# Kernel tuning notes

Measured on AMD Instinct MI355X. Metric: run time of the kernel, lower is better.

## Reference

```python
"""One inference step of a hybrid gated-branch decoder (DEPTH trunk layers, shared weights for both request groups).

Each layer: h = RMSNorm(x); ONE combined input projection h @ w_in whose columns are partitioned into
  branch A  gated linear attention (GLA): q,k (4 heads x 128), v (4 x 256), SiLU gate path (1024), low-rank decay input (16)
  branch B  dilated sliding-window softmax attention: 3 head groups x 4 heads x 128 for q,k,v with (window, dilation)
            (128,1), (512,4), (2048,16); keys gathered by stride; the groups' outputs for head slot j are combined
            weighted by their softmax denominators (softmax over per-group log-sum-exp); SiLU gate path (512)
  branch C  cross-attention into 256 memory tokens (4 heads x 128) plus SiLU gate path (512)
  merge gates: 3 x D_MODEL per-channel sigmoid gates
Each branch output times SiLU(gate path) is projected to D_MODEL, the three are merged by their sigmoid gates, then one
output projection and a residual add. One final RMSNorm.

Inputs:
  x_prompt (BATCH, SEQ, D_MODEL)           positions 0..SEQ-1
  x_sample (DEC_BATCH, DEC_SEQ, D_MODEL)   positions PAST_LEN..PAST_LEN+DEC_SEQ-1
  mem_prompt (BATCH, 256, D_MODEL)
  state_gla (DEPTH, DEC_BATCH, 4, 128, 256)                     GLA recurrent matrix state
  cache_swa_w128 (DEPTH, DEC_BATCH, min(128, PAST_LEN), 2, 4, 128)   last rows of [k (rotary applied), v]
  cache_swa_w512 (DEPTH, DEC_BATCH, min(512, PAST_LEN), 2, 4, 128)
  cache_swa_w2048 (DEPTH, DEC_BATCH, min(2048, PAST_LEN), 2, 4, 128)
  cache_mem_kv (DEPTH, DEC_BATCH, 256, 2, 4, 128)                memory keys / values
  weights with a leading DEPTH axis (g_final has none)
Returns the tuple
  (y_prompt (BATCH, SEQ, D_MODEL), y_sample (DEC_BATCH, DEC_SEQ, D_MODEL),
   gla_prompt (DEPTH, BATCH, 4, 128, 256),
   swa_w128_prompt (DEPTH, BATCH, min(128, SEQ), 2, 4, 128), swa_w512_prompt (.., min(512, SEQ), ..),
   swa_w2048_prompt (.., min(2048, SEQ), ..), mem_kv_prompt (DEPTH, BATCH, 256, 2, 4, 128),
   gla_sample (DEPTH, DEC_BATCH, 4, 128, 256),
   swa_w128_sample (DEPTH, DEC_BATCH, min(128, PAST_LEN), 2, 4, 128), swa_w512_sample, swa_w2048_sample)
"""
import jax, jax.numpy as jnp
from jax import lax
import numpy as np

D_MODEL = 2048
BATCH = 2
SEQ = 8192
DEPTH = 1
DEC_BATCH = 32
DEC_SEQ = 1
PAST_LEN = 16384

N_MEM = 256
EPS = 1e-6
ROPE_THETA = 10000.0
NEG = -1e30

GLA_HEADS = 4
GLA_DK = D_MODEL // 16
GLA_DV = D_MODEL // 8
GLA_RANK = 16
GLA_TAU = 16.0
GLA_CHUNK = 64
GLA_KW = GLA_HEADS * GLA_DK
GLA_VW = GLA_HEADS * GLA_DV

SWA_PATTERNS = ((128, 1), (512, 4), (2048, 16))
SWA_GROUPS = 3
SWA_HEADS = 4
SWA_HD = D_MODEL // 16
SWA_W = SWA_HEADS * SWA_HD
SWA_BLK = 128

MEM_HEADS = 4
MEM_HD = D_MODEL // 16
MEM_W = MEM_HEADS * MEM_HD

N_BRANCH = 3
IN_SIZES = (GLA_KW, GLA_KW, GLA_VW, GLA_VW, GLA_RANK,
            SWA_GROUPS * SWA_W, SWA_GROUPS * SWA_W, SWA_GROUPS * SWA_W, SWA_W,
            MEM_W, MEM_W, N_BRANCH * D_MODEL)
IN_TOTAL = 2 * GLA_KW + 2 * GLA_VW + GLA_RANK + 3 * SWA_GROUPS * SWA_W + SWA_W + 2 * MEM_W + N_BRANCH * D_MODEL


def _rmsnorm(x, g):
    xf = x.astype(jnp.float32)
    y = xf * lax.rsqrt(jnp.mean(xf * xf, axis=-1, keepdims=True) + EPS)
    return (y * g.astype(jnp.float32)).astype(x.dtype)


def _heads(t, n_heads, hd):
    return t.reshape(t.shape[0], t.shape[1], n_heads, hd)


def _rope(x, pos):
    half = x.shape[-1] // 2
    inv = ROPE_THETA ** (-jnp.arange(half, dtype=jnp.float32) / half)
    ang = pos.astype(jnp.float32)[:, None] * inv[None, :]
    cos = jnp.cos(ang)[None, :, None, :]
    sin = jnp.sin(ang)[None, :, None, :]
    xf = x.astype(jnp.float32)
    x1, x2 = xf[..., :half], xf[..., half:]
    return jnp.concatenate([x1 * cos - x2 * sin, x2 * cos + x1 * sin], axis=-1).astype(x.dtype)


def _gla(q, k, v, log_a, s0):
    """Per-token causal GLA recurrence S_t = diag(a_t) S_{t-1} + k_t^T v_t, o_t = q_t S_t, evaluated chunkwise.
    q, k, log_a: (B, L, H, DK); v: (B, L, H, DV); s0: (B, H, DK, DV). Returns o (B, L, H, DV) f32, S (B, H, DK, DV) f32."""
    B, L, H, DK = q.shape
    DV = v.shape[-1]
    C = min(GLA_CHUNK, L)
    Lp = -(-L // C) * C
    n = Lp // C
    padw = ((0, 0), (0, Lp - L), (0, 0), (0, 0))

    def chunks(t):
        t = jnp.pad(t.astype(jnp.float32), padw)
        return t.reshape(B, n, C, H, t.shape[-1]).transpose(1, 0, 3, 2, 4)

    qc = chunks(q) * (DK ** -0.5)
    kc, vc, ac = chunks(k), chunks(v), chunks(log_a)
    causal = jnp.tril(jnp.ones((C, C), dtype=bool))[:, :, None]

    def step(S, inp):
        qi, ki, vi, ai = inp
        b = jnp.cumsum(ai, axis=2)
        diff = b[:, :, :, None, :] - b[:, :, None, :, :]
        decay = jnp.exp(jnp.where(causal, diff, -jnp.inf))
        A = jnp.einsum('bhtk,bhsk,bhtsk->bhts', qi, ki, decay)
        o = jnp.einsum('bhts,bhsv->bhtv', A, vi) + jnp.einsum('bhtk,bhkv->bhtv', qi * jnp.exp(b), S)
        b_end = b[:, :, -1:, :]
        S_new = jnp.exp(b_end[:, :, 0, :])[..., None] * S + jnp.einsum('bhsk,bhsv->bhkv', ki * jnp.exp(b_end - b), vi)
        return S_new, o

    S, o = lax.scan(step, s0.astype(jnp.float32), (qc, kc, vc, ac))
    o = o.transpose(1, 0, 3, 2, 4).reshape(B, Lp, H, DV)[:, :L]
    return o, S


def _dilated_prompt(q, k, v, window, dil):
    """Causal dilated window attention: query t reads t - m*dil, m = 0..window//dil.
    Strided gather = reshape into dil residue subsequences, then banded 128-query blocks (previous + current key block).
    q, k, v: (B, S, H, E). Returns o (B, S, H, E) f32 and lse (B, S, H) f32."""
    B, S, H, E = q.shape
    n_keys = window // dil
    blk = SWA_BLK
    unit = dil * blk
    Sp = -(-S // unit) * unit
    nb = Sp // unit
    padw = ((0, 0), (0, Sp - S), (0, 0), (0, 0))

    def split(t):
        t = jnp.pad(t.astype(jnp.float32), padw)
        return t.reshape(B, nb * blk, dil, H, E).transpose(0, 2, 1, 3, 4).reshape(B, dil, nb, blk, H, E)

    def with_prev(t):
        prev = jnp.concatenate([jnp.zeros_like(t[:, :, :1]), t[:, :, :-1]], axis=2)
        return jnp.concatenate([prev, t], axis=3)

    qb = split(q) * (E ** -0.5)
    kk, vv = with_prev(split(k)), with_prev(split(v))
    s = jnp.einsum('brnqhe,brnkhe->brnhqk', qb, kk)
    qi = jnp.arange(blk)[:, None]
    ki = jnp.arange(2 * blk)[None, :]
    delta = blk + qi - ki
    band = (delta >= 0) & (delta <= n_keys)
    valid = band[None] & ((jnp.arange(nb)[:, None, None] > 0) | (ki[None] >= blk))
    s = jnp.where(valid[None, None, :, None], s, NEG)
    m = jnp.max(s, axis=-1, keepdims=True)
    p = jnp.exp(s - m)
    den = jnp.sum(p, axis=-1)
    o = jnp.einsum('brnhqk,brnkhe->brnqhe', p, vv) / den.transpose(0, 1, 2, 4, 3)[..., None]
    lse = (m[..., 0] + jnp.log(den)).transpose(0, 1, 2, 4, 3)
    o = o.reshape(B, dil, nb * blk, H, E).transpose(0, 2, 1, 3, 4).reshape(B, Sp, H, E)[:, :S]
    lse = lse.reshape(B, dil, nb * blk, H).transpose(0, 2, 1, 3).reshape(B, Sp, H)[:, :S]
    return o, lse


def _dilated_step(q, k_new, v_new, buf, window, dil):
    """Same attention for new tokens appended after a window buffer buf (DB, Lb, 2, H, E) of the last Lb rows.
    Returns o (DB, L, H, E) f32, lse (DB, L, H) f32, updated buffer (DB, Lb, 2, H, E)."""
    Lb = buf.shape[1]
    L, E = q.shape[1], q.shape[-1]
    n_keys = window // dil
    kv_all = jnp.concatenate([buf, jnp.stack([k_new, v_new], axis=2)], axis=1)
    idx = Lb + jnp.arange(L)[:, None] - dil * jnp.arange(n_keys + 1)[None, :]
    valid = idx >= 0
    g = kv_all[:, jnp.maximum(idx, 0)].astype(jnp.float32)
    s = jnp.einsum('blhe,blmhe->blhm', q.astype(jnp.float32) * (E ** -0.5), g[:, :, :, 0])
    s = jnp.where(valid[None, :, None, :], s, NEG)
    m = jnp.max(s, axis=-1, keepdims=True)
    p = jnp.exp(s - m)
    den = jnp.sum(p, axis=-1)
    o = jnp.einsum('blhm,blmhe->blhe', p, g[:, :, :, 1]) / den[..., None]
    lse = m[..., 0] + jnp.log(den)
    return o, lse, kv_all[:, L:]


def _mem_kv(mem, g_mem, w_mem_kv):
    kv = _rmsnorm(mem, g_mem) @ w_mem_kv
    return kv.reshape(mem.shape[0], mem.shape[1], 2, MEM_HEADS, MEM_HD)


def _layer(x, mem_kv, gla_s0, swa_bufs, pos0, g_norm, w_in, w_alpha2, b_alpha, g_gla_out,
           w_proj_a, w_proj_b, w_proj_c, w_out):
    nbat, L, _ = x.shape
    h = _rmsnorm(x, g_norm)
    z = h @ w_in
    cuts = [int(c) for c in np.cumsum(IN_SIZES)[:-1]]
    gq, gk, gv, gr, ga, sq, sk, sv, sr, mq, mr, gts = jnp.split(z, cuts, axis=-1)

    log_a = jax.nn.log_sigmoid((ga @ w_alpha2 + b_alpha).astype(jnp.float32)) / GLA_TAU
    o_a, gla_s = _gla(_heads(gq, GLA_HEADS, GLA_DK), _heads(gk, GLA_HEADS, GLA_DK),
                      _heads(gv, GLA_HEADS, GLA_DV), _heads(log_a, GLA_HEADS, GLA_DK), gla_s0)
    o_a = _rmsnorm(o_a, g_gla_out.reshape(GLA_HEADS, GLA_DV)).reshape(nbat, L, GLA_VW).astype(x.dtype)
    y_a = (o_a * jax.nn.silu(gr)) @ w_proj_a

    pos = pos0 + jnp.arange(L, dtype=jnp.int32)
    n_sh = SWA_GROUPS * SWA_HEADS
    q_b = _rope(_heads(sq, n_sh, SWA_HD), pos)
    k_b = _rope(_heads(sk, n_sh, SWA_HD), pos)
    v_b = _heads(sv, n_sh, SWA_HD)
    outs, lses, new_bufs = [], [], []
    for gi, (win, dil) in enumerate(SWA_PATTERNS):
        hsl = slice(gi * SWA_HEADS, (gi + 1) * SWA_HEADS)
        qg, kg, vg = q_b[:, :, hsl], k_b[:, :, hsl], v_b[:, :, hsl]
        if swa_bufs is None:
            o, lse = _dilated_prompt(qg, kg, vg, win, dil)
            buf = jnp.stack([kg, vg], axis=2)[:, L - min(win, L):]
        else:
            o, lse, buf = _dilated_step(qg, kg, vg, swa_bufs[gi], win, dil)
        outs.append(o)
        lses.append(lse)
        new_bufs.append(buf)
    w_grp = jax.nn.softmax(jnp.stack(lses, axis=0), axis=0)[..., None]
    o_b = jnp.sum(w_grp * jnp.stack(outs, axis=0), axis=0).reshape(nbat, L, SWA_W).astype(x.dtype)
    y_b = (o_b * jax.nn.silu(sr)) @ w_proj_b

    qm = _heads(mq, MEM_HEADS, MEM_HD).astype(jnp.float32) * (MEM_HD ** -0.5)
    sc = jnp.einsum('blhe,bmhe->bhlm', qm, mem_kv[:, :, 0].astype(jnp.float32))
    pm = jax.nn.softmax(sc, axis=-1)
    o_c = jnp.einsum('bhlm,bmhe->blhe', pm, mem_kv[:, :, 1].astype(jnp.float32)).reshape(nbat, L, MEM_W).astype(x.dtype)
    y_c = (o_c * jax.nn.silu(mr)) @ w_proj_c

    g_a, g_b, g_c = jnp.split(jax.nn.sigmoid(gts), N_BRANCH, axis=-1)
    x = x + (g_a * y_a + g_b * y_b + g_c * y_c) @ w_out
    return x, gla_s, new_bufs


def setup_inputs(seed: int = 0) -> dict:
    key = jax.random.key(seed)
    ks = jax.random.split(key, 24)

    def nrm(k, shape, scale):
        return jax.random.normal(k, shape, jnp.float32) * scale

    swa_len = [min(w, PAST_LEN) for w, _ in SWA_PATTERNS]
    return {
        "x_prompt": nrm(ks[0], (BATCH, SEQ, D_MODEL), 1.0),
        "x_sample": nrm(ks[1], (DEC_BATCH, DEC_SEQ, D_MODEL), 1.0),
        "mem_prompt": nrm(ks[2], (BATCH, N_MEM, D_MODEL), 1.0),
        "state_gla": nrm(ks[3], (DEPTH, DEC_BATCH, GLA_HEADS, GLA_DK, GLA_DV), 0.5),
        "cache_swa_w128": nrm(ks[4], (DEPTH, DEC_BATCH, swa_len[0], 2, SWA_HEADS, SWA_HD), 1.0),
        "cache_swa_w512": nrm(ks[5], (DEPTH, DEC_BATCH, swa_len[1], 2, SWA_HEADS, SWA_HD), 1.0),
        "cache_swa_w2048": nrm(ks[6], (DEPTH, DEC_BATCH, swa_len[2], 2, SWA_HEADS, SWA_HD), 1.0),
        "cache_mem_kv": nrm(ks[7], (DEPTH, DEC_BATCH, N_MEM, 2, MEM_HEADS, MEM_HD), 1.0),
        "g_norm": 1.0 + nrm(ks[8], (DEPTH, D_MODEL), 0.02),
        "w_in": nrm(ks[9], (DEPTH, D_MODEL, IN_TOTAL), D_MODEL ** -0.5),
        "w_alpha2": nrm(ks[10], (DEPTH, GLA_RANK, GLA_KW), GLA_RANK ** -0.5),
        "b_alpha": nrm(ks[11], (DEPTH, GLA_KW), 0.1),
        "g_gla_out": 1.0 + nrm(ks[12], (DEPTH, GLA_VW), 0.02),
        "g_mem": 1.0 + nrm(ks[13], (DEPTH, D_MODEL), 0.02),
        "w_mem_kv": nrm(ks[14], (DEPTH, D_MODEL, 2 * MEM_W), D_MODEL ** -0.5),
        "w_proj_a": nrm(ks[15], (DEPTH, GLA_VW, D_MODEL), GLA_VW ** -0.5),
        "w_proj_b": nrm(ks[16], (DEPTH, SWA_W, D_MODEL), SWA_W ** -0.5),
        "w_proj_c": nrm(ks[17], (DEPTH, MEM_W, D_MODEL), MEM_W ** -0.5),
        "w_out": nrm(ks[18], (DEPTH, D_MODEL, D_MODEL), D_MODEL ** -0.5),
        "g_final": 1.0 + nrm(ks[19], (D_MODEL,), 0.02),
    }


def reference(x_prompt, x_sample, mem_prompt, state_gla, cache_swa_w128, cache_swa_w512, cache_swa_w2048,
              cache_mem_kv, g_norm, w_in, w_alpha2, b_alpha, g_gla_out, g_mem, w_mem_kv, w_proj_a, w_proj_b,
              w_proj_c, w_out, g_final):
    hp, hs = x_prompt, x_sample
    gla_p, gla_s, mem_p = [], [], []
    swa_p = [[], [], []]
    swa_s = [[], [], []]
    for l in range(DEPTH):
        lw = (g_norm[l], w_in[l], w_alpha2[l], b_alpha[l], g_gla_out[l], w_proj_a[l], w_proj_b[l], w_proj_c[l], w_out[l])
        mkv_p = _mem_kv(mem_prompt, g_mem[l], w_mem_kv[l])
        s0 = jnp.zeros((hp.shape[0], GLA_HEADS, GLA_DK, GLA_DV), jnp.float32)
        hp, sp, bufs_p = _layer(hp, mkv_p, s0, None, 0, *lw)
        hs, ss, bufs_s = _layer(hs, cache_mem_kv[l], state_gla[l],
                                (cache_swa_w128[l], cache_swa_w512[l], cache_swa_w2048[l]), PAST_LEN, *lw)
        gla_p.append(sp)
        gla_s.append(ss)
        mem_p.append(mkv_p)
        for gi in range(SWA_GROUPS):
            swa_p[gi].append(bufs_p[gi])
            swa_s[gi].append(bufs_s[gi])
    y_prompt = _rmsnorm(hp, g_final)
    y_sample = _rmsnorm(hs, g_final)
    gla_prompt = jnp.stack(gla_p)
    swa_w128_prompt = jnp.stack(swa_p[0])
    swa_w512_prompt = jnp.stack(swa_p[1])
    swa_w2048_prompt = jnp.stack(swa_p[2])
    mem_kv_prompt = jnp.stack(mem_p)
    gla_sample = jnp.stack(gla_s)
    swa_w128_sample = jnp.stack(swa_s[0])
    swa_w512_sample = jnp.stack(swa_s[1])
    swa_w2048_sample = jnp.stack(swa_s[2])
    return (y_prompt, y_sample, gla_prompt, swa_w128_prompt, swa_w512_prompt, swa_w2048_prompt, mem_kv_prompt,
            gla_sample, swa_w128_sample, swa_w512_sample, swa_w2048_sample)
```

## Files before the change

### kernel.hip

```cpp
#include <hip/hip_runtime.h>
#include <cstdio>
#include <cstdint>
#define LAS __attribute__((address_space(3)))
#define GAS __attribute__((address_space(1)))
#define MK_N_LAUNCHES 1
namespace pg8 {
#define PG8_LAS __attribute__((address_space(3)))
typedef unsigned short bf16_t;
typedef short bf16x8 __attribute__((ext_vector_type(8)));
typedef float f32x4 __attribute__((ext_vector_type(4)));
typedef unsigned u32x4 __attribute__((ext_vector_type(4)));
constexpr int BM = 256, BK = 64, HALF = 128, HTB = HALF * BK * 2  , STAGE_BYTES = 8 * HTB, NXCD = 8, WGM = 8;

__host__ __device__ __forceinline__ int lds_byte(int r, int c) { const int st = (r >> 4) * 2 + (c >> 5), rr = r & 15, cc = c & 31, ob = rr * 64 + cc * 2; return st * 1024 + (ob ^ (((ob >> 9) & 1) << 5)); }
__host__ __device__ __forceinline__ void stage_rc(int b, int& R, int& C) { const int st = b / 1024, sb = b % 1024, swz = sb ^ (((sb >> 9) & 1) << 5); R = (st >> 1) * 16 + swz / 64; C = (st & 1) * 32 + (swz % 64) / 2; }
__host__ __device__ __forceinline__ int perm32(int rho) { const int n = rho >> 4, i = rho & 15; return 8 * (i >> 2) + 4 * n + (i & 3); }

struct Unit { int pm, pn; };
struct Gemm { const bf16_t* A; const bf16_t* Bt; int M, N, K; };

struct StaticOrder {
    int nM, nN, nwg, G, c;
    __host__ __device__ void init(int M, int N, int G_, int c_) { nM = M / BM; nN = N / BM; nwg = nM * nN; G = G_; c = c_; }
    __host__ __device__ bool next(int i, Unit& u) const {
        const long L = (long)i * G + c; if (L >= nwg) return false;
        int wgid = (int)L; { const int q = nwg / NXCD, r = nwg % NXCD, xcd = wgid % NXCD, off = wgid / NXCD; wgid = (xcd < r ? xcd * (q + 1) : r * (q + 1) + (xcd - r) * q) + off; }
        const int nig = WGM * nN, gid = wgid / nig, fm = gid * WGM, gsz = (nM - fm) < WGM ? (nM - fm) : WGM;
        u.pm = fm + ((wgid % nig) % gsz); u.pn = (wgid % nig) / gsz; return true;
    }
    __device__ __forceinline__ void a_ready(const Unit&) const {}
    __device__ __forceinline__ void done(const Unit&) const {}
};

__device__ __forceinline__ unsigned cvt_pk_bf16(float lo, float hi) { unsigned r; asm volatile("v_cvt_pk_bf16_f32 %0, %1, %2" : "=v"(r) : "v"(lo), "v"(hi)); return r; }

template <class Epi, class Sched, bool ALIGN_EPI = false, bool SP2 = false>
__device__ __forceinline__ void gemm_phase(PG8_LAS unsigned char* lds, const Gemm g, const Sched& S, const Epi& E) {
    const int tid = threadIdx.x, wid = __builtin_amdgcn_readfirstlane(tid >> 6), lane = tid & 63, wr = wid >> 2, wc = wid & 3, fr = lane & 15, fq = lane >> 4;
    const int K = g.K, nt = K / BK;
    unsigned voffA[2], voffB[2];
#pragma unroll
    for (int i = 0; i < 2; ++i) { int R, C; stage_rc(tid * 16 + i * 8192, R, C); const int Rb = Epi::PERM ? ((R & ~31) + perm32(R & 31)) : R;
        voffA[i] = (unsigned)(R * K + C) * 2u; voffB[i] = (unsigned)(Rb * K + C) * 2u; }
    const size_t kstep = (size_t)(BK * 2);
    const size_t hstep = (size_t)HALF * K * 2;
    const size_t tstep = 2 * hstep;
    const unsigned ldsw = (unsigned)wid * 1024u;
    const int aoff = lds_byte(wr * 64 + fr, fq * 8), boff = lds_byte(wc * 32 + fr, fq * 8);
#define PG8_SA(b, h) (((b) * 2 + (h)) * HTB)
#define PG8_SB(b, h) ((4 + (b) * 2 + (h)) * HTB)
#define PG8_STAGE(bufoff, gbase, voff) do { _Pragma("unroll") for (int _i = 0; _i < 2; ++_i) \
        __builtin_amdgcn_global_load_lds((const unsigned*)((const char*)(gbase) + (voff)[_i]), (PG8_LAS unsigned*)(lds + (bufoff) + ldsw + _i * 8192), 16, 0, 0); } while (0)
#define PG8_LDA(dst, b, h) do { _Pragma("unroll") for (int m = 0; m < 4; ++m) _Pragma("unroll") for (int k = 0; k < 2; ++k) dst[m][k] = *(const PG8_LAS bf16x8*)(lds + PG8_SA(b, h) + aoff + m * 2048 + k * 1024); } while (0)
#define PG8_LDB(dst, b, h) do { _Pragma("unroll") for (int n = 0; n < 2; ++n) _Pragma("unroll") for (int k = 0; k < 2; ++k) dst[n][k] = *(const PG8_LAS bf16x8*)(lds + PG8_SB(b, h) + boff + n * 2048 + k * 1024); } while (0)
#define PG8_MMA(ai, bj, At, Bt) do { __builtin_amdgcn_s_setprio(1); _Pragma("unroll") for (int m = 0; m < 4; ++m) _Pragma("unroll") for (int n = 0; n < 2; ++n) _Pragma("unroll") for (int k = 0; k < 2; ++k) \
        acc[ai][bj][m][n] = __builtin_amdgcn_mfma_f32_16x16x32_bf16(Bt[n][k], At[m][k], acc[ai][bj][m][n], 0, 0, 0); __builtin_amdgcn_s_setprio(0); } while (0)
#define PG8_WAIT_V(n) asm volatile("s_waitcnt vmcnt(" #n ")" ::: "memory")
#define PG8_WAIT_L(n) asm volatile("s_waitcnt lgkmcnt(" #n ")" ::: "memory")
#define PG8_BAR __builtin_amdgcn_s_barrier()
#define PG8_SCHED __builtin_amdgcn_sched_barrier(0)
    Unit cur, nxt; int ui = 0;
    if (!S.next(0, cur)) return;
    f32x4 acc[2][2][4][2];
#pragma unroll
    for (int a = 0; a < 2; ++a)
#pragma unroll
        for (int b = 0; b < 2; ++b)
#pragma unroll
            for (int m = 0; m < 4; ++m)
#pragma unroll
                for (int n = 0; n < 2; ++n) acc[a][b][m][n] = (f32x4){0.f, 0.f, 0.f, 0.f};
    bf16x8 At[4][2], B0[2][2], B1[2][2];
    const char* cA = (const char*)g.A + (size_t)cur.pm * tstep; const char* cB = (const char*)g.Bt + (size_t)cur.pn * tstep;
    S.a_ready(cur);
    if constexpr (SP2) {
        PG8_STAGE(PG8_SB(0, 0), cB, voffB); PG8_STAGE(PG8_SB(0, 1), cB + hstep, voffB); PG8_STAGE(PG8_SA(0, 0), cA, voffA); PG8_STAGE(PG8_SA(0, 1), cA + hstep, voffA);
        if (wr == 1) PG8_BAR;
        PG8_WAIT_V(2); PG8_BAR;
        PG8_STAGE(PG8_SB(1, 0), cB + kstep, voffB); PG8_STAGE(PG8_SA(1, 0), cA + kstep, voffA); PG8_STAGE(PG8_SB(1, 1), cB + hstep + kstep, voffB);
        PG8_WAIT_V(6); PG8_BAR;
    } else {
        PG8_STAGE(PG8_SB(0, 0), cB, voffB); PG8_STAGE(PG8_SA(0, 0), cA, voffA); PG8_STAGE(PG8_SB(0, 1), cB + hstep, voffB); PG8_STAGE(PG8_SA(0, 1), cA + hstep, voffA);
        if (wr == 1) PG8_BAR;
        PG8_WAIT_V(4); PG8_BAR;
        PG8_STAGE(PG8_SB(1, 0), cB + kstep, voffB); PG8_STAGE(PG8_SA(1, 0), cA + kstep, voffA); PG8_STAGE(PG8_SB(1, 1), cB + hstep + kstep, voffB);
        PG8_WAIT_V(6); PG8_BAR;
    }
    for (;;) {
        const bool has_next = S.next(ui + 1, nxt);
        const char* nA = has_next ? (const char*)g.A + (size_t)nxt.pm * tstep : cA; const char* nB = has_next ? (const char*)g.Bt + (size_t)nxt.pn * tstep : cB;
        for (int t = 0; t < nt; t += 2) {
            const bool last = (t == nt - 2);
            const char* a1 = cA + (size_t)(t + 1) * kstep;
            const char* a2 = last ? nA : cA + (size_t)(t + 2) * kstep; const char* b2 = last ? nB : cB + (size_t)(t + 2) * kstep;
            const char* a3 = a2 + kstep; const char* b3 = b2 + kstep;
            if (last && has_next) S.a_ready(nxt);
            if constexpr (Epi::HAS_MID) { if (t == Epi::T1 || t == Epi::T2) E.mid(acc, cur, t, wr, wc, fr, fq); }
            if constexpr (SP2) {
            PG8_LDB(B0, 0, 0); PG8_LDB(B1, 0, 1); PG8_SCHED; PG8_LDA(At, 0, 0); PG8_STAGE(PG8_SA(1, 1), a1 + hstep, voffA);
            PG8_WAIT_V(8); PG8_WAIT_L(0); PG8_BAR; PG8_MMA(0, 0, At, B0); PG8_MMA(0, 1, At, B1); PG8_BAR; PG8_SCHED;
            PG8_LDA(At, 0, 1); PG8_STAGE(PG8_SB(0, 0), b2, voffB); PG8_STAGE(PG8_SB(0, 1), b2 + hstep, voffB); PG8_STAGE(PG8_SA(0, 0), a2, voffA);
            PG8_WAIT_V(8); PG8_WAIT_L(0); PG8_BAR; PG8_MMA(1, 0, At, B0); PG8_MMA(1, 1, At, B1); PG8_BAR; PG8_SCHED;
            PG8_LDB(B0, 1, 0); PG8_LDB(B1, 1, 1); PG8_SCHED; PG8_LDA(At, 1, 0); PG8_STAGE(PG8_SA(0, 1), a2 + hstep, voffA);
            PG8_WAIT_V(8); PG8_WAIT_L(0); PG8_BAR; PG8_MMA(0, 0, At, B0); PG8_MMA(0, 1, At, B1); PG8_BAR; PG8_SCHED;
            PG8_LDA(At, 1, 1); PG8_STAGE(PG8_SB(1, 0), b3, voffB); PG8_STAGE(PG8_SB(1, 1), b3 + hstep, voffB); PG8_STAGE(PG8_SA(1, 0), a3, voffA);
            PG8_WAIT_V(8); PG8_WAIT_L(0); PG8_BAR; PG8_MMA(1, 0, At, B0); PG8_MMA(1, 1, At, B1); PG8_BAR; PG8_SCHED;
            } else {
            PG8_LDB(B0, 0, 0); PG8_SCHED; PG8_LDA(At, 0, 0); PG8_STAGE(PG8_SA(1, 1), a1 + hstep, voffA);
            PG8_WAIT_L(8); PG8_BAR; PG8_WAIT_L(0); PG8_MMA(0, 0, At, B0); PG8_BAR; PG8_SCHED;
            PG8_LDB(B1, 0, 1); PG8_STAGE(PG8_SB(0, 0), b2, voffB);
            PG8_BAR; PG8_WAIT_L(0); PG8_MMA(0, 1, At, B1); PG8_BAR;
            PG8_LDA(At, 0, 1); PG8_STAGE(PG8_SA(0, 0), a2, voffA);
            PG8_BAR; PG8_WAIT_L(0); PG8_MMA(1, 0, At, B0); PG8_BAR; PG8_SCHED;
            PG8_STAGE(PG8_SB(0, 1), b2 + hstep, voffB);
            PG8_WAIT_V(6); PG8_BAR; PG8_MMA(1, 1, At, B1); PG8_BAR;
            PG8_LDB(B0, 1, 0); PG8_SCHED; PG8_LDA(At, 1, 0); PG8_STAGE(PG8_SA(0, 1), a2 + hstep, voffA);
            PG8_WAIT_L(8); PG8_BAR; PG8_WAIT_L(0); PG8_MMA(0, 0, At, B0); PG8_BAR; PG8_SCHED;
            PG8_LDB(B1, 1, 1); PG8_STAGE(PG8_SB(1, 0), b3, voffB);
            PG8_BAR; PG8_WAIT_L(0); PG8_MMA(0, 1, At, B1); PG8_BAR;
            PG8_LDA(At, 1, 1); PG8_STAGE(PG8_SA(1, 0), a3, voffA);
            PG8_BAR; PG8_WAIT_L(0); PG8_MMA(1, 0, At, B0); PG8_BAR; PG8_SCHED;
            PG8_STAGE(PG8_SB(1, 1), b3 + hstep, voffB);
            PG8_WAIT_V(6); PG8_BAR; PG8_MMA(1, 1, At, B1); PG8_BAR;
            }
        }
        if constexpr (ALIGN_EPI) { if (wr == 0) PG8_BAR; }
        if constexpr (!Epi::AFTER_DRAIN) { E(acc, cur, wr, wc, fr, fq); S.done(cur); }
        if (!has_next) break;
#pragma unroll
        for (int a = 0; a < 2; ++a)
#pragma unroll
            for (int b = 0; b < 2; ++b)
#pragma unroll
                for (int m = 0; m < 4; ++m)
#pragma unroll
                    for (int n = 0; n < 2; ++n) acc[a][b][m][n] = (f32x4){0.f, 0.f, 0.f, 0.f};
        cur = nxt; cA = nA; cB = nB; ++ui;
        if constexpr (ALIGN_EPI) { if (wr == 1) PG8_BAR; }
    }
    PG8_WAIT_V(0);
    if constexpr (!ALIGN_EPI) { if (wr == 0) PG8_BAR; }
    PG8_BAR;
    if constexpr (Epi::AFTER_DRAIN) { E.fused(acc, cur, wr, wc, fr, fq, lds, wid, lane); S.done(cur); }
#undef PG8_SA
#undef PG8_SB
#undef PG8_STAGE
#undef PG8_LDA
#undef PG8_LDB
#undef PG8_MMA
#undef PG8_WAIT_V
#undef PG8_WAIT_L
#undef PG8_BAR
#undef PG8_SCHED
}
}
#define XB_TMO      128
#define XB_XCNT(j)  (256  + 64 * (j))
#define XB_XSUB(j)  (1280 + 64 * (j))
#define XB_XGEN(j)  (2304 + 64 * (j))
#define XB_TOP      3328
#define XB_TOPGEN   3392
#define XCD_BAR_WORDS 3456
#define XB_SPIN_CAP (1u << 18)

__device__ __forceinline__ unsigned xb_ld(unsigned* p)              { return __hip_atomic_load(p, __ATOMIC_RELAXED, __HIP_MEMORY_SCOPE_AGENT); }
__device__ __forceinline__ unsigned xb_add(unsigned* p, unsigned v) { return __hip_atomic_fetch_add(p, v, __ATOMIC_RELAXED, __HIP_MEMORY_SCOPE_AGENT); }
__device__ __forceinline__ unsigned xb_xcc_id() { return (unsigned)__builtin_amdgcn_s_getreg((3 << 11) | 20) & 0xFu; }
#define XB_SPIN(cond, bar) do { unsigned _sp = 0; while (cond) { __builtin_amdgcn_s_sleep(1); \
    if ((++_sp & 255u) == 0u) { if (xb_ld(&(bar)[XB_TMO])) break; if (_sp > XB_SPIN_CAP) { atomicAdd(&(bar)[XB_TMO], 1u); break; } } } } while (0)

struct XcdBarrier {
    unsigned* bar; unsigned x;
    volatile LAS unsigned* st;
};

__device__ __forceinline__ XcdBarrier xcd_barrier_post(unsigned* bar, volatile LAS unsigned* st) {
    XcdBarrier b; b.bar = bar; b.x = xb_xcc_id(); b.st = st;
    if (threadIdx.x == 0) (void)xb_add(&bar[XB_XCNT(b.x)], 1u);
    return b;
}
__device__ __forceinline__ void xcd_barrier_complete(unsigned* bar, unsigned x, unsigned& nloc, unsigned& nx) {
    const unsigned G = gridDim.x * gridDim.y * gridDim.z;
    unsigned sum, cnt, mine, sp = 0u;
    for (;;) {
        sum = 0u; cnt = 0u; mine = 0u;
#pragma unroll
        for (unsigned j = 0; j < 16; ++j) { const unsigned c = xb_ld(&bar[XB_XCNT(j)]); sum += c; cnt += (c > 0u) ? 1u : 0u; mine = (j == x) ? c : mine; }
        if (sum == G) break;
        __builtin_amdgcn_s_sleep(1);
        if ((++sp & 255u) == 0u) { if (xb_ld(&bar[XB_TMO])) break; if (sp > XB_SPIN_CAP) { atomicAdd(&bar[XB_TMO], 1u); break; } }
    }
    nloc = mine > 0u ? mine : 1u; nx = cnt > 0u ? cnt : 1u;
}

__device__ __forceinline__ void xcd_barrier(const XcdBarrier& b) {
    asm volatile("s_waitcnt vmcnt(0)" ::: "memory");
    __syncthreads();
    if (threadIdx.x == 0) {
        unsigned* bar = b.bar;
        __builtin_amdgcn_s_waitcnt(0);
        unsigned nloc = b.st[0], nx = b.st[1];
        if (nloc == 0u) { xcd_barrier_complete(bar, b.x, nloc, nx); b.st[0] = nloc; b.st[1] = nx; }
        const unsigned old = xb_add(&bar[XB_XSUB(b.x)], 1u);
        const unsigned gen = old / nloc;
        if (old + 1u == (gen + 1u) * nloc) {
            __builtin_amdgcn_fence(__ATOMIC_RELEASE, "agent");
            asm volatile("s_waitcnt vmcnt(0)" ::: "memory");
            const unsigned og = xb_add(&bar[XB_TOP], 1u);
            const unsigned tg = og / nx;
            if (og + 1u == (tg + 1u) * nx) xb_add(&bar[XB_TOPGEN], 1u);
            else XB_SPIN(xb_ld(&bar[XB_TOPGEN]) == tg, bar);
            __builtin_amdgcn_fence(__ATOMIC_ACQUIRE, "agent");
            xb_add(&bar[XB_XGEN(b.x)], 1u);
            asm volatile("s_waitcnt vmcnt(0)" ::: "memory");
        } else {
            XB_SPIN(xb_ld(&bar[XB_XGEN(b.x)]) == gen, bar);
            __builtin_amdgcn_fence(__ATOMIC_ACQUIRE, "agent");
            asm volatile("s_waitcnt vmcnt(0)" ::: "memory");
        }
    }
    __syncthreads();
}

typedef unsigned short bf16_t;
typedef short bf16x8 __attribute__((ext_vector_type(8)));
typedef float f32x4 __attribute__((ext_vector_type(4)));
typedef float f32x2 __attribute__((ext_vector_type(2)));
typedef unsigned u32x4 __attribute__((ext_vector_type(4)));
typedef unsigned u32x2 __attribute__((ext_vector_type(2)));
typedef GAS unsigned gu32;

constexpr int NWAVES = 8, NTHR = 512;
constexpr int DM = 2048, SEQ = 8192, MP = 16384, MS = 32, MT = 16640;
constexpr int NIN = 15616, NIN_SRC = 15376;
constexpr float RMS_EPS = 1e-6f;
constexpr float QSCALE = 0.08838834764831845f;

constexpr size_t OFF_YP = 0, OFF_YS = 33554432, OFF_GLAP = OFF_YS + 65536, OFF_SWP0 = OFF_GLAP + 262144, OFF_SWP1 = OFF_SWP0 + 262144,
                 OFF_SWP2 = OFF_SWP1 + 1048576, OFF_MEMKV = OFF_SWP2 + 4194304, OFF_GLAS = OFF_MEMKV + 524288, OFF_SWS0 = OFF_GLAS + 4194304,
                 OFF_SWS1 = OFF_SWS0 + 4194304, OFF_SWS2 = OFF_SWS1 + 16777216, OUT_TOTAL = OFF_SWS2 + 67108864;
static_assert(OUT_TOTAL == 132186112, "output size");

constexpr size_t MiB = 1u << 20;
constexpr size_t WS_CTL = 0, CTL_ZERO_BYTES = 1 * MiB;
constexpr size_t WS_WTIN = 1 * MiB, WS_WTMID = 62 * MiB, WS_WTOUT = 70 * MiB, WS_WTMEM = 78 * MiB, WS_MEMH = 82 * MiB, WS_ROPEC = 84 * MiB, WS_ROPES = 87 * MiB,
                 WS_MKV = 90 * MiB, WS_GA = 91 * MiB, WS_ROWSS = 93 * MiB, WS_LSE = 96 * MiB, WS_GLAD = 97 * MiB, WS_H = 98 * MiB  , WS_GQ = 163 * MiB,
                 WS_GK = 180 * MiB, WS_GV = 197 * MiB, WS_GR = 230 * MiB, WS_SQ = 263 * MiB, WS_SK = 312 * MiB, WS_SV = 361 * MiB, WS_SR = 410 * MiB, WS_MQ = 427 * MiB,
                 WS_MR = 444 * MiB, WS_GT = 461 * MiB, WS_MERGED = 656 * MiB, WS_OB = 721 * MiB, WS_SLOC = 769 * MiB, WS_SSTART = 801 * MiB, WS_END = 833 * MiB;
constexpr int CW_BAR = 4096;

constexpr int LDS_BYTES = 163840;
constexpr int MISC_OFF = 163840 - 256;

struct Params { const float* in[20]; float* out; unsigned char* ws; int ph_lo, ph_hi; };

struct Ctx {
    LAS unsigned char* lds;
    int tid, lane, wave, vcu, G;
    const float* const* in; float* out; unsigned char* ws;
};

__device__ __forceinline__ float bf2f(unsigned short b) { return __uint_as_float(((unsigned)b) << 16); }
__device__ __forceinline__ unsigned short f2bf(float f) { unsigned u = __float_as_uint(f); return (unsigned short)((u + 0x7fffu + ((u >> 16) & 1u)) >> 16); }
__device__ __forceinline__ unsigned pk2(float lo, float hi) { return (unsigned)f2bf(lo) | ((unsigned)f2bf(hi) << 16); }
__device__ __forceinline__ float fsigmoid(float x) { return __fdividef(1.f, 1.f + __expf(-x)); }
__device__ __forceinline__ float fsilu(float x) { return __fdividef(x, 1.f + __expf(-x)); }
__device__ __forceinline__ float wave_sum(float v) {
#pragma unroll
    for (int o = 1; o < 64; o <<= 1) v += __shfl_xor(v, o);
    return v;
}
__device__ __forceinline__ float wave_max(float v) {
#pragma unroll
    for (int o = 1; o < 64; o <<= 1) v = fmaxf(v, __shfl_xor(v, o));
    return v;
}
__device__ __forceinline__ f32x4 mfma16(bf16x8 a, bf16x8 b, f32x4 c) { return __builtin_amdgcn_mfma_f32_16x16x32_bf16(a, b, c, 0, 0, 0); }
#define LDS_WAIT() asm volatile("s_waitcnt lgkmcnt(0)" ::: "memory")

__device__ __forceinline__ int win_srccol(int n) {
    if (n < 3072) return n;
    if (n < 6144) { const int seg = (n < 4608) ? 0 : 1; const int jj = n - (seg ? 4608 : 3072); const int head = jj >> 7, p = jj & 127; const int e = (p & 1) ? 64 + (p >> 1) : (p >> 1);
                    return (seg ? 4624 : 3088) + head * 128 + e; }
    if (n < 7680) return 6160 + (n - 6144);
    if (n < 8192) return 7696 + (n - 7680);
    if (n < 8704) return 8208 + (n - 8192);
    if (n < 9216) return 8720 + (n - 8704);
    if (n < 15360) return 9232 + (n - 9216);
    if (n < 15376) return 3072 + (n - 15360);
    return -1;
}
template <bool MAPPED>
__device__ __forceinline__ void p0_transpose_item(const float* W, int Nsrc, int nblk, bf16_t* WT, int ldk, int col_off, LAS float* scr, int item, int lane) {
    const int kb = item / nblk, nb = item % nblk, k0 = 64 * kb, n0 = 32 * nb;
    const int nn = n0 + (lane & 31); const int sc = MAPPED ? win_srccol(nn) : nn;
#pragma unroll 8
    for (int i = 0; i < 32; ++i) { const int kk = 2 * i + (lane >> 5); scr[kk * 33 + (lane & 31)] = (sc >= 0) ? W[(size_t)(k0 + kk) * Nsrc + sc] : 0.f; }
    LDS_WAIT(); asm volatile("" ::: "memory");
    const int c = lane & 7;
#pragma unroll
    for (int j = 0; j < 4; ++j) { const int n = (lane >> 3) + 8 * j; const LAS float* s = scr + (8 * c) * 33 + n;
        u32x4 o; o.x = pk2(s[0 * 33], s[1 * 33]); o.y = pk2(s[2 * 33], s[3 * 33]); o.z = pk2(s[4 * 33], s[5 * 33]); o.w = pk2(s[6 * 33], s[7 * 33]);
        *(u32x4*)(WT + (size_t)(n0 + n) * ldk + col_off + k0 + 8 * c) = o; }
    LDS_WAIT(); asm volatile("" ::: "memory");
}
__device__ __forceinline__ void rms_row_to_bf16(const float* xrow, const float* g, bf16_t* orow, int lane) {
    const f32x4* xr = (const f32x4*)xrow + lane; const f32x4* gr = (const f32x4*)g + lane;
    f32x4 v[8]; float s = 0.f;
#pragma unroll
    for (int j = 0; j < 8; ++j) { v[j] = xr[64 * j]; s += (v[j].x * v[j].x + v[j].y * v[j].y) + (v[j].z * v[j].z + v[j].w * v[j].w); }
    const float r = rsqrtf(wave_sum(s) * (1.f / DM) + RMS_EPS);
    u32x2* o8 = (u32x2*)orow + lane;
#pragma unroll
    for (int j = 0; j < 8; ++j) { const f32x4 gg = gr[64 * j]; u32x2 w; w.x = pk2(v[j].x * r * gg.x, v[j].y * r * gg.y); w.y = pk2(v[j].z * r * gg.z, v[j].w * r * gg.w); o8[64 * j] = w; }
}
__device__ __forceinline__ void p0_prep(const Ctx& C) {
    LAS float* scr = (LAS float*)(C.lds + C.wave * 16384);
    const int gw = C.vcu * NWAVES + C.wave, NGW = C.G * NWAVES, lane = C.lane;
    unsigned char* ws = C.ws;
    constexpr int I_IN = 32 * (NIN / 32), I_A = 16 * 64, I_B = 8 * 64, I_C = 8 * 64, I_O = 32 * 64, I_M = 32 * 32;
    constexpr int NITEMS = I_IN + I_A + I_B + I_C + I_O + I_M;
    for (int it = gw; it < NITEMS; it += NGW) {
        int r = it;
        if (r < I_IN) { p0_transpose_item<true>(C.in[9], NIN_SRC, NIN / 32, (bf16_t*)(ws + WS_WTIN), DM, 0, scr, r, lane); continue; } r -= I_IN;
        if (r < I_A) { p0_transpose_item<false>(C.in[15], DM, 64, (bf16_t*)(ws + WS_WTMID), DM, 0, scr, r, lane); continue; } r -= I_A;
        if (r < I_B) { p0_transpose_item<false>(C.in[16], DM, 64, (bf16_t*)(ws + WS_WTMID), DM, 1024, scr, r, lane); continue; } r -= I_B;
        if (r < I_C) { p0_transpose_item<false>(C.in[17], DM, 64, (bf16_t*)(ws + WS_WTMID), DM, 1536, scr, r, lane); continue; } r -= I_C;
        if (r < I_O) { p0_transpose_item<false>(C.in[18], DM, 64, (bf16_t*)(ws + WS_WTOUT), DM, 0, scr, r, lane); continue; } r -= I_O;
        p0_transpose_item<false>(C.in[14], 1024, 32, (bf16_t*)(ws + WS_WTMEM), DM, 0, scr, r, lane);
    }
    bf16_t* H = (bf16_t*)(ws + WS_H);
    for (int m = gw; m < MT + 512; m += NGW) {
        if (m < MP) rms_row_to_bf16(C.in[0] + (size_t)m * DM, C.in[8], H + (size_t)m * DM, lane);
        else if (m < MP + MS) rms_row_to_bf16(C.in[1] + (size_t)(m - MP) * DM, C.in[8], H + (size_t)m * DM, lane);
        else if (m < MT) { u32x4* o = (u32x4*)(H + (size_t)m * DM) + lane; const u32x4 z = {0u, 0u, 0u, 0u};
#pragma unroll
            for (int j = 0; j < 4; ++j) o[64 * j] = z; }
        else rms_row_to_bf16(C.in[2] + (size_t)(m - MT) * DM, C.in[13], (bf16_t*)(ws + WS_MEMH) + (size_t)(m - MT) * DM, lane);
    }
    float* rc = (float*)(ws + WS_ROPEC); float* rs = (float*)(ws + WS_ROPES);
    const int gt = C.vcu * NTHR + C.tid, NGT = C.G * NTHR;
    for (int i = gt; i < 8193 * 64; i += NGT) {
        const int p = i >> 6, f = i & 63; const double pos = (p == 8192) ? 16384.0 : (double)p;
        double inv = 1.0, b = 0.86596432336006535;
        for (int e = f; e; e >>= 1) { if (e & 1) inv *= b; b *= b; }
        const double rev = pos * inv * 0.15915494309189535;
        const float fr = (float)(rev - (double)(long long)rev);
        rc[i] = __builtin_amdgcn_cosf(fr); rs[i] = __builtin_amdgcn_sinf(fr);
    }
}

using pg8::Unit;
struct EpiIn {
    static constexpr bool PERM = true, AFTER_DRAIN = false, HAS_MID = false; static constexpr int T1 = -1, T2 = -1;
    unsigned char* ws; float* out;
    __device__ __forceinline__ void mid(f32x4 (&)[2][2][4][2], const Unit&, int, int, int, int, int) const {}
    __device__ __forceinline__ void operator()(const f32x4 (&acc)[2][2][4][2], const Unit& u, int wr, int wc, int fr, int fq) const {
        const int pn = u.pn, rbase = u.pm * 256 + wr * 64 + fr, cl = wc * 32 + 8 * fq;
        if (pn < 12 || (pn >= 30 && pn < 60)) {
            bf16_t* base; int pitch, ct, mode;
            if (pn < 2)       { base = (bf16_t*)(ws + WS_GQ); pitch = 512;  ct = pn * 256;        mode = 0; }
            else if (pn < 4)  { base = (bf16_t*)(ws + WS_GK); pitch = 512;  ct = (pn - 2) * 256;  mode = 0; }
            else if (pn < 8)  { base = (bf16_t*)(ws + WS_GV); pitch = 1024; ct = (pn - 4) * 256;  mode = 0; }
            else if (pn < 12) { base = (bf16_t*)(ws + WS_GR); pitch = 1024; ct = (pn - 8) * 256;  mode = 1; }
            else if (pn < 32) { base = (bf16_t*)(ws + WS_SR); pitch = 512;  ct = (pn - 30) * 256; mode = 1; }
            else if (pn < 34) { base = (bf16_t*)(ws + WS_MQ); pitch = 512;  ct = (pn - 32) * 256; mode = 3; }
            else if (pn < 36) { base = (bf16_t*)(ws + WS_MR); pitch = 512;  ct = (pn - 34) * 256; mode = 1; }
            else              { base = (bf16_t*)(ws + WS_GT); pitch = 6144; ct = (pn - 36) * 256; mode = 2; }
#pragma unroll
            for (int ai = 0; ai < 2; ++ai)
#pragma unroll
                for (int m = 0; m < 4; ++m) { bf16_t* rowp = base + (size_t)(rbase + ai * 128 + m * 16) * pitch + ct + cl;
#pragma unroll
                    for (int bj = 0; bj < 2; ++bj) { f32x4 v0 = acc[ai][bj][m][0], v1 = acc[ai][bj][m][1];
                        if (mode == 1) { v0 = (f32x4){fsilu(v0.x), fsilu(v0.y), fsilu(v0.z), fsilu(v0.w)}; v1 = (f32x4){fsilu(v1.x), fsilu(v1.y), fsilu(v1.z), fsilu(v1.w)}; }
                        else if (mode == 2) { v0 = (f32x4){fsigmoid(v0.x), fsigmoid(v0.y), fsigmoid(v0.z), fsigmoid(v0.w)}; v1 = (f32x4){fsigmoid(v1.x), fsigmoid(v1.y), fsigmoid(v1.z), fsigmoid(v1.w)}; }
                        else if (mode == 3) { v0 = v0 * QSCALE; v1 = v1 * QSCALE; }
                        u32x4 w; w.x = pk2(v0.x, v0.y); w.y = pk2(v0.z, v0.w); w.z = pk2(v1.x, v1.y); w.w = pk2(v1.z, v1.w);
                        *(u32x4*)(rowp + bj * 128) = w; } }
        } else if (pn < 24) {
            const bool isK = pn >= 18; const int t6 = isK ? pn - 18 : pn - 12; const int i0 = cl >> 1;
            bf16_t* base = (bf16_t*)(ws + (isK ? WS_SK : WS_SQ));
            const float* rc = (const float*)(ws + WS_ROPEC); const float* rs = (const float*)(ws + WS_ROPES);
#pragma unroll
            for (int ai = 0; ai < 2; ++ai)
#pragma unroll
                for (int m = 0; m < 4; ++m) { const int r = rbase + ai * 128 + m * 16; const int pidx = r < MP ? (r & 8191) : 8192;
                    const f32x4 c4 = *(const f32x4*)(rc + pidx * 64 + i0), s4 = *(const f32x4*)(rs + pidx * 64 + i0);
                    bf16_t* rowp = base + (size_t)r * 1536 + t6 * 256 + cl;
#pragma unroll
                    for (int bj = 0; bj < 2; ++bj) { const f32x4 v0 = acc[ai][bj][m][0], v1 = acc[ai][bj][m][1];
                        const f32x4 x1 = {v0.x, v0.z, v1.x, v1.z}, x2 = {v0.y, v0.w, v1.y, v1.w};
                        f32x4 y1 = x1 * c4 - x2 * s4, y2 = x2 * c4 + x1 * s4;
                        if (!isK) { y1 = y1 * QSCALE; y2 = y2 * QSCALE; }
                        u32x4 w; w.x = pk2(y1.x, y2.x); w.y = pk2(y1.y, y2.y); w.z = pk2(y1.z, y2.z); w.w = pk2(y1.w, y2.w);
                        *(u32x4*)(rowp + bj * 128) = w;
                        if (isK) { const int hg = 2 * t6 + bj, gi = hg >> 2, jh = hg & 3, W = 128 << (2 * gi);
                            float* dst = nullptr;
                            if (r < MP) { const int b = r >> 13, t = r & 8191; if (t >= SEQ - W) dst = out + (gi == 0 ? OFF_SWP0 : gi == 1 ? OFF_SWP1 : OFF_SWP2) + ((size_t)(b * W + (t - (SEQ - W))) * 2) * 512 + jh * 128; }
                            else if (r < MP + MS) dst = out + (gi == 0 ? OFF_SWS0 : gi == 1 ? OFF_SWS1 : OFF_SWS2) + ((size_t)((r - MP) * W + (W - 1)) * 2) * 512 + jh * 128;
                            if (dst) { *(f32x4*)(dst + i0) = y1; *(f32x4*)(dst + 64 + i0) = y2; } } } }
        } else if (pn < 30) {
            const int t6 = pn - 24; bf16_t* base = (bf16_t*)(ws + WS_SV);
#pragma unroll
            for (int ai = 0; ai < 2; ++ai)
#pragma unroll
                for (int m = 0; m < 4; ++m) { const int r = rbase + ai * 128 + m * 16; bf16_t* rowp = base + (size_t)r * 1536 + t6 * 256 + cl;
#pragma unroll
                    for (int bj = 0; bj < 2; ++bj) { const f32x4 v0 = acc[ai][bj][m][0], v1 = acc[ai][bj][m][1];
                        u32x4 w; w.x = pk2(v0.x, v0.y); w.y = pk2(v0.z, v0.w); w.z = pk2(v1.x, v1.y); w.w = pk2(v1.z, v1.w);
                        *(u32x4*)(rowp + bj * 128) = w;
                        const int hg = 2 * t6 + bj, gi = hg >> 2, jh = hg & 3, W = 128 << (2 * gi);
                        float* dst = nullptr;
                        if (r < MP) { const int b = r >> 13, t = r & 8191; if (t >= SEQ - W) dst = out + (gi == 0 ? OFF_SWP0 : gi == 1 ? OFF_SWP1 : OFF_SWP2) + ((size_t)(b * W + (t - (SEQ - W))) * 2 + 1) * 512 + jh * 128; }
                        else if (r < MP + MS) dst = out + (gi == 0 ? OFF_SWS0 : gi == 1 ? OFF_SWS1 : OFF_SWS2) + ((size_t)((r - MP) * W + (W - 1)) * 2 + 1) * 512 + jh * 128;
                        if (dst) { *(f32x4*)(dst + cl) = v0; *(f32x4*)(dst + cl + 4) = v1; } } }
        } else {
            if (wc == 0 && fq < 2) { float* ga = (float*)(ws + WS_GA);
#pragma unroll
                for (int ai = 0; ai < 2; ++ai)
#pragma unroll
                    for (int m = 0; m < 4; ++m) { float* p = ga + (size_t)(rbase + ai * 128 + m * 16) * 16 + 8 * fq; *(f32x4*)p = acc[ai][0][m][0]; *(f32x4*)(p + 4) = acc[ai][0][m][1]; } }
        }
    }
};
struct EpiMem {
    static constexpr bool PERM = false, AFTER_DRAIN = false, HAS_MID = false; static constexpr int T1 = -1, T2 = -1;
    float* o32; bf16_t* o16;
    __device__ __forceinline__ void mid(f32x4 (&)[2][2][4][2], const Unit&, int, int, int, int, int) const {}
    __device__ __forceinline__ void operator()(const f32x4 (&acc)[2][2][4][2], const Unit& u, int wr, int wc, int fr, int fq) const {
        const int row0 = u.pm * 256 + wr * 64 + fr, col0 = u.pn * 256 + wc * 32 + 4 * fq;
#pragma unroll
        for (int ai = 0; ai < 2; ++ai)
#pragma unroll
            for (int m = 0; m < 4; ++m) { const size_t ro = (size_t)(row0 + ai * 128 + m * 16) * 1024 + col0;
#pragma unroll
                for (int bj = 0; bj < 2; ++bj)
#pragma unroll
                    for (int n = 0; n < 2; ++n) { const f32x4 v = acc[ai][bj][m][n]; *(f32x4*)(o32 + ro + bj * 128 + n * 16) = v;
                        u32x2 w; w.x = pk2(v.x, v.y); w.y = pk2(v.z, v.w); *(u32x2*)(o16 + ro + bj * 128 + n * 16) = w; } }
    }
};
struct EpiMid {
    static constexpr bool PERM = true, AFTER_DRAIN = false, HAS_MID = true; static constexpr int T1 = 16, T2 = 24;
    const bf16_t* GT; bf16_t* merged;
    __device__ __forceinline__ void mid(f32x4 (&acc)[2][2][4][2], const Unit& u, int t, int wr, int wc, int fr, int fq) const {
        const int c0 = u.pn * 256 + wc * 32 + 8 * fq; const int gn = (t == T1) ? 0 : 2048;
        unsigned rb = (unsigned)(u.pm * 256 + wr * 64 + fr); asm volatile("" : "+v"(rb));
#pragma unroll
        for (int ai = 0; ai < 2; ++ai)
#pragma unroll
            for (int m = 0; m < 4; ++m) { const bf16_t* gp = GT + ((rb + (unsigned)(ai * 128 + m * 16)) * 6144u + (unsigned)(gn + c0));
#pragma unroll
                for (int bj = 0; bj < 2; ++bj) { const u32x4 a = *(const u32x4*)(gp + bj * 128), b = *(const u32x4*)(gp + 2048 + bj * 128);
                    f32x4 r0, r1;
                    r0.x = __fdividef(__uint_as_float(a.x << 16), fmaxf(__uint_as_float(b.x << 16), 1e-30f)); r0.y = __fdividef(__uint_as_float(a.x & 0xffff0000u), fmaxf(__uint_as_float(b.x & 0xffff0000u), 1e-30f));
                    r0.z = __fdividef(__uint_as_float(a.y << 16), fmaxf(__uint_as_float(b.y << 16), 1e-30f)); r0.w = __fdividef(__uint_as_float(a.y & 0xffff0000u), fmaxf(__uint_as_float(b.y & 0xffff0000u), 1e-30f));
                    r1.x = __fdividef(__uint_as_float(a.z << 16), fmaxf(__uint_as_float(b.z << 16), 1e-30f)); r1.y = __fdividef(__uint_as_float(a.z & 0xffff0000u), fmaxf(__uint_as_float(b.z & 0xffff0000u), 1e-30f));
                    r1.z = __fdividef(__uint_as_float(a.w << 16), fmaxf(__uint_as_float(b.w << 16), 1e-30f)); r1.w = __fdividef(__uint_as_float(a.w & 0xffff0000u), fmaxf(__uint_as_float(b.w & 0xffff0000u), 1e-30f));
                    acc[ai][bj][m][0] = acc[ai][bj][m][0] * r0; acc[ai][bj][m][1] = acc[ai][bj][m][1] * r1; }
                __builtin_amdgcn_sched_barrier(0); }
    }
    __device__ __forceinline__ void operator()(const f32x4 (&acc)[2][2][4][2], const Unit& u, int wr, int wc, int fr, int fq) const {
        const int rbase = u.pm * 256 + wr * 64 + fr, c0 = u.pn * 256 + wc * 32 + 8 * fq;
#pragma unroll
        for (int ai = 0; ai < 2; ++ai)
#pragma unroll
            for (int m = 0; m < 4; ++m) { const size_t r = (size_t)(rbase + ai * 128 + m * 16); const bf16_t* gp = GT + r * 6144 + 4096 + c0; bf16_t* op = merged + r * DM + c0;
#pragma unroll
                for (int bj = 0; bj < 2; ++bj) { const u32x4 g = *(const u32x4*)(gp + bj * 128); const f32x4 v0 = acc[ai][bj][m][0], v1 = acc[ai][bj][m][1];
                    u32x4 w; w.x = pk2(v0.x * __uint_as_float(g.x << 16), v0.y * __uint_as_float(g.x & 0xffff0000u)); w.y = pk2(v0.z * __uint_as_float(g.y << 16), v0.w * __uint_as_float(g.y & 0xffff0000u));
                    w.z = pk2(v1.x * __uint_as_float(g.z << 16), v1.y * __uint_as_float(g.z & 0xffff0000u)); w.w = pk2(v1.z * __uint_as_float(g.w << 16), v1.w * __uint_as_float(g.w & 0xffff0000u));
                    *(u32x4*)(op + bj * 128) = w; } }
    }
};
struct EpiOut {
    static constexpr bool PERM = false, AFTER_DRAIN = false, HAS_MID = false; static constexpr int T1 = -1, T2 = -1;
    const float* xp; const float* xs; float* out; float* rowss;
    __device__ __forceinline__ void mid(f32x4 (&)[2][2][4][2], const Unit&, int, int, int, int, int) const {}
    __device__ __forceinline__ void operator()(const f32x4 (&acc)[2][2][4][2], const Unit& u, int wr, int wc, int fr, int fq) const {
        const int row0 = u.pm * 256 + wr * 64 + fr, col0 = u.pn * 256 + wc * 32 + 4 * fq;
#pragma unroll
        for (int ai = 0; ai < 2; ++ai)
#pragma unroll
            for (int m = 0; m < 4; ++m) { const int r = row0 + ai * 128 + m * 16;
                const float* xr = (r < MP) ? xp + (size_t)r * DM : xs + (size_t)(r - MP) * DM; float* orow = (r < MP) ? out + OFF_YP + (size_t)r * DM : out + OFF_YS + (size_t)(r - MP) * DM;
                const bool ok = r < MP + MS; float ss = 0.f;
                if (ok) {
#pragma unroll
                    for (int bj = 0; bj < 2; ++bj)
#pragma unroll
                        for (int n = 0; n < 2; ++n) { const int c = col0 + bj * 128 + n * 16; const f32x4 v = acc[ai][bj][m][n] + *(const f32x4*)(xr + c); *(f32x4*)(orow + c) = v;
                            ss += (v.x * v.x + v.y * v.y) + (v.z * v.z + v.w * v.w); } }
                ss += __shfl_xor(ss, 16); ss += __shfl_xor(ss, 32);
                if (fq == 0) rowss[(size_t)r * 32 + u.pn * 4 + wc] = ss; }
    }
};
struct ShiftOrder : pg8::StaticOrder {
    __host__ __device__ void init2(int M, int N, int G_, int c_, int shift) { init(M, N, G_, (c_ - shift + G_) % G_); }
};

struct AttnArgs {
    const bf16_t* q; long qstride;
    const bf16_t* k; long kstride; const bf16_t* v; long vstride; int k_first;
    bf16_t* o; long ostride; float* lse; long lstride; const bf16_t* gate; long gstride;
};
constexpr int AT_KP = 272, AT_VP = 528, AT_VOFF = 256 * AT_KP;
template <int MODE>
__device__ __forceinline__ void attn_item(LAS unsigned char* lds, const AttnArgs& a, int tid_in) {
    constexpr int NP = (MODE == 0) ? 5 : 8;
    LAS unsigned char* Ks = lds; LAS unsigned char* Vt = lds + AT_VOFF;
    int tid = tid_in; asm volatile("" : "+v"(tid));
    const int lane = tid & 63, wid = tid >> 6, h = lane >> 4, l15 = lane & 15;
    {
        u32x4 kv[8], vv[8];
#pragma unroll
        for (int it = 0; it < 8; ++it) { const int c = tid + 512 * it, row = c >> 4, ch = c & 15; const u32x4 z = {0u, 0u, 0u, 0u};
            kv[it] = (row >= a.k_first) ? *(const u32x4*)(a.k + (unsigned)(row * (int)a.kstride + ch * 8)) : z;
            vv[it] = (row >= a.k_first) ? *(const u32x4*)(a.v + (unsigned)(row * (int)a.vstride + ch * 8)) : z; }
#pragma unroll
        for (int it = 0; it < 8; ++it) { const int c = tid + 512 * it, row = c >> 4, ch = c & 15;
            *(LAS u32x4*)(Ks + row * AT_KP + ch * 16) = kv[it];
            LAS unsigned short* vp = (LAS unsigned short*)(Vt + (ch * 8) * AT_VP + row * 2);
            vp[0 * (AT_VP / 2)] = (unsigned short)(vv[it].x & 0xffffu); vp[1 * (AT_VP / 2)] = (unsigned short)(vv[it].x >> 16);
            vp[2 * (AT_VP / 2)] = (unsigned short)(vv[it].y & 0xffffu); vp[3 * (AT_VP / 2)] = (unsigned short)(vv[it].y >> 16);
            vp[4 * (AT_VP / 2)] = (unsigned short)(vv[it].z & 0xffffu); vp[5 * (AT_VP / 2)] = (unsigned short)(vv[it].z >> 16);
            vp[6 * (AT_VP / 2)] = (unsigned short)(vv[it].w & 0xffffu); vp[7 * (AT_VP / 2)] = (unsigned short)(vv[it].w >> 16); }
    }
    const int jq = 16 * wid + l15;
    bf16x8 qf[4];
#pragma unroll
    for (int ks = 0; ks < 4; ++ks) qf[ks] = *(const bf16x8*)(a.q + (unsigned)(jq * (int)a.qstride + 8 * h + 32 * ks));
    __syncthreads();
    const int kb0 = (MODE == 0) ? (wid & ~1) : 0;
    f32x4 sc[2 * NP];
#pragma unroll
    for (int i = 0; i < 2 * NP; ++i) { f32x4 c = {0.f, 0.f, 0.f, 0.f};
#pragma unroll
        for (int ks = 0; ks < 4; ++ks) { const bf16x8 kf = *(const LAS bf16x8*)(Ks + (16 * (kb0 + i) + l15) * AT_KP + (8 * h + 32 * ks) * 2); c = mfma16(kf, qf[ks], c); }
        sc[i] = c; }
    float mx = -1e30f;
#pragma unroll
    for (int i = 0; i < 2 * NP; ++i)
#pragma unroll
        for (int r = 0; r < 4; ++r) { if (MODE == 0) { const int kk = 16 * (kb0 + i) + 4 * h + r; const bool ok = (kk >= jq) && (kk <= jq + 128) && (kk >= a.k_first); sc[i][r] = ok ? sc[i][r] : -1e30f; }
            mx = fmaxf(mx, sc[i][r]); }
    mx = fmaxf(mx, __shfl_xor(mx, 16)); mx = fmaxf(mx, __shfl_xor(mx, 32));
    float den = 0.f;
#pragma unroll
    for (int i = 0; i < 2 * NP; ++i)
#pragma unroll
        for (int r = 0; r < 4; ++r) { const float p = (sc[i][r] > -1e29f) ? __expf(sc[i][r] - mx) : 0.f; sc[i][r] = p; den += p; }
    den += __shfl_xor(den, 16); den += __shfl_xor(den, 32);
    f32x4 oa[8];
#pragma unroll
    for (int nb = 0; nb < 8; ++nb) oa[nb] = (f32x4){0.f, 0.f, 0.f, 0.f};
#pragma unroll
    for (int p = 0; p < NP; ++p) {
        bf16x8 pf; { const unsigned w0 = pk2(sc[2 * p][0], sc[2 * p][1]), w1 = pk2(sc[2 * p][2], sc[2 * p][3]), w2 = pk2(sc[2 * p + 1][0], sc[2 * p + 1][1]), w3 = pk2(sc[2 * p + 1][2], sc[2 * p + 1][3]);
            const u32x4 w = {w0, w1, w2, w3}; pf = __builtin_bit_cast(bf16x8, w); }
#pragma unroll
        for (int nb = 0; nb < 8; ++nb) { const LAS unsigned char* vp = Vt + (16 * nb + l15) * AT_VP + (16 * kb0 + 32 * p + 4 * h) * 2;
            const u32x2 lo = *(const LAS u32x2*)vp, hi = *(const LAS u32x2*)(vp + 32); const u32x4 w = {lo.x, lo.y, hi.x, hi.y};
            oa[nb] = mfma16(__builtin_bit_cast(bf16x8, w), pf, oa[nb]); }
    }
    const float rinv = __fdividef(1.f, den);
    bf16_t* op = a.o + (unsigned)(jq * (int)a.ostride + 4 * h);
#pragma unroll
    for (int nb = 0; nb < 8; ++nb) { f32x4 v = oa[nb] * rinv;
        if (MODE == 1) { const u32x2 g = *(const u32x2*)(a.gate + (unsigned)(jq * (int)a.gstride + 16 * nb + 4 * h));
            v.x *= __uint_as_float(g.x << 16); v.y *= __uint_as_float(g.x & 0xffff0000u); v.z *= __uint_as_float(g.y << 16); v.w *= __uint_as_float(g.y & 0xffff0000u); }
        u32x2 w; w.x = pk2(v.x, v.y); w.y = pk2(v.z, v.w); *(u32x2*)(op + 16 * nb) = w; }
    if (MODE == 0 && h == 0) a.lse[(unsigned)(jq * (int)a.lstride)] = mx + __logf(den);
    __syncthreads();
}

__device__ __forceinline__ void p2_attention(const Ctx& C) {
    unsigned char* ws = C.ws;
    for (int it = C.vcu; it < 2048; it += C.G) {
        AttnArgs a;
        if (it < 1536) {
            const int b = it / 768, rem = it % 768, hg = rem >> 6, rest = rem & 63, gi = hg >> 2, jh = hg & 3, dil = 1 << (2 * gi), nbr = 64 >> (2 * gi);
            const int r = rest / nbr, nb = rest % nbr;
            const long row0 = (long)b * SEQ + (long)nb * 128 * dil + r;
            a.q = (const bf16_t*)(ws + WS_SQ) + row0 * 1536 + hg * 128; a.qstride = (long)dil * 1536;
            const long krow0 = row0 - 128L * dil;
            a.k = (const bf16_t*)(ws + WS_SK) + krow0 * 1536 + hg * 128; a.kstride = (long)dil * 1536;
            a.v = (const bf16_t*)(ws + WS_SV) + krow0 * 1536 + hg * 128; a.vstride = (long)dil * 1536;
            a.k_first = (nb == 0) ? 128 : 0;
            a.o = (bf16_t*)(ws + WS_OB) + (size_t)gi * MP * 512 + row0 * 512 + jh * 128; a.ostride = (long)dil * 512;
            a.lse = (float*)(ws + WS_LSE) + (size_t)gi * MP * 4 + row0 * 4 + jh; a.lstride = (long)dil * 4;
            a.gate = nullptr; a.gstride = 0;
            attn_item<0>(C.lds, a, C.tid);
        } else {
            const int i2 = it - 1536, b = i2 >> 8, hh = (i2 >> 6) & 3, nb = i2 & 63;
            const long row0 = (long)b * SEQ + nb * 128;
            a.q = (const bf16_t*)(ws + WS_MQ) + row0 * 512 + hh * 128; a.qstride = 512;
            a.k = (const bf16_t*)(ws + WS_MKV) + (long)b * 256 * 1024 + hh * 128; a.kstride = 1024;
            a.v = (const bf16_t*)(ws + WS_MKV) + (long)b * 256 * 1024 + 512 + hh * 128; a.vstride = 1024; a.k_first = 0;
            a.o = (bf16_t*)(ws + WS_H) + row0 * DM + 1536 + hh * 128; a.ostride = DM; a.lse = nullptr; a.lstride = 0;
            a.gate = (const bf16_t*)(ws + WS_MR) + row0 * 512 + hh * 128; a.gstride = 512;
            attn_item<1>(C.lds, a, C.tid);
        }
    }
}

constexpr int GL_QT = 0, GL_KT = 17408, GL_KH = 34816, GL_VT = 53248, GL_AM = 90112, GL_GA = 99328, GL_TOT = 103424, GL_DV = 105472, GL_SSQ = 105984, GL_RINV = 108032, GL_KR = 108288, GL_QR = 125696;
constexpr int GL_P272 = 272, GL_P144 = 144;
template <bool FULL>
__device__ __forceinline__ void gla_item(const Ctx& C, int item) {
    LAS unsigned char* lds = C.lds; unsigned char* ws = C.ws;
    const int tid0 = C.tid;
    const int b = item >> 7, hh = (item >> 5) & 3, sc = item & 31;
    const long row0 = (long)b * SEQ + sc * 256;
    const bf16_t* GQ = (const bf16_t*)(ws + WS_GQ); const bf16_t* GK = (const bf16_t*)(ws + WS_GK); const bf16_t* GV = (const bf16_t*)(ws + WS_GV);
    const float* GA = (const float*)(ws + WS_GA);
    f32x4 S[8][2];
    if (FULL) { const float* sp = (const float*)(ws + WS_SSTART) + (size_t)item * 32768;
        unsigned sbase = (unsigned)((4 * ((tid0 & 63) >> 4)) * 256 + 32 * (tid0 >> 6) + (tid0 & 15)); asm volatile("" : "+v"(sbase));
#pragma unroll
        for (int kt = 0; kt < 8; ++kt)
#pragma unroll
            for (int vt = 0; vt < 2; ++vt)
#pragma unroll
                for (int r = 0; r < 4; ++r) S[kt][vt][r] = sp[sbase + (unsigned)((16 * kt + r) * 256 + 16 * vt)];
    } else {
#pragma unroll
        for (int kt = 0; kt < 8; ++kt)
#pragma unroll
            for (int vt = 0; vt < 2; ++vt) S[kt][vt] = (f32x4){0.f, 0.f, 0.f, 0.f};
    }
    float bsum = 0.f;
#pragma unroll 1
    for (int ch = 0; ch < 4; ++ch) {
        const long crow = row0 + ch * 64;
        int tid = tid0; asm volatile("" : "+v"(tid));
        const int lane = tid & 63, wid = tid >> 6, h4 = lane >> 4, l15 = lane & 15, kcol = tid & 127, tg = tid >> 7;
        float wa[16]; float bia;
        { unsigned kc = (unsigned)(hh * 128 + kcol); asm volatile("" : "+v"(kc));
#pragma unroll
          for (int r = 0; r < 16; ++r) wa[r] = C.in[10][r * 512 + kc];
          bia = C.in[11][kc]; }
        const unsigned crow32 = (unsigned)crow;
        if (tid < 256) ((LAS f32x4*)(lds + GL_GA))[tid] = ((const f32x4*)(GA + (size_t)crow32 * 16))[tid];
        {
            u32x4 vv[4], kk2[2], qq2[2];
#pragma unroll
            for (int it = 0; it < 4; ++it) { const unsigned c = tid + 512 * it, s = c >> 5, cc = c & 31; vv[it] = *(const u32x4*)(GV + ((crow32 + s) * 1024u + hh * 256 + cc * 8)); }
#pragma unroll
            for (int it = 0; it < 2; ++it) { const unsigned c = tid + 512 * it, s = c >> 4, cc = c & 15; kk2[it] = *(const u32x4*)(GK + ((crow32 + s) * 512u + hh * 128 + cc * 8));
                if (FULL) qq2[it] = *(const u32x4*)(GQ + ((crow32 + s) * 512u + hh * 128 + cc * 8)); }
#pragma unroll
            for (int it = 0; it < 2; ++it) { const unsigned c = tid + 512 * it, s = c >> 4, cc = c & 15; *(LAS u32x4*)(lds + GL_KR + s * GL_P272 + cc * 16) = kk2[it];
                if (FULL) *(LAS u32x4*)(lds + GL_QR + s * GL_P272 + cc * 16) = qq2[it]; }
#pragma unroll
            for (int it = 0; it < 4; ++it) { const int c = tid + 512 * it, s = c >> 5, cc = c & 31;
                LAS unsigned short* vp = (LAS unsigned short*)(lds + GL_VT + (cc * 8) * GL_P144 + s * 2);
                vp[0 * (GL_P144 / 2)] = (unsigned short)(vv[it].x & 0xffffu); vp[1 * (GL_P144 / 2)] = (unsigned short)(vv[it].x >> 16);
                vp[2 * (GL_P144 / 2)] = (unsigned short)(vv[it].y & 0xffffu); vp[3 * (GL_P144 / 2)] = (unsigned short)(vv[it].y >> 16);
                vp[4 * (GL_P144 / 2)] = (unsigned short)(vv[it].z & 0xffffu); vp[5 * (GL_P144 / 2)] = (unsigned short)(vv[it].z >> 16);
                vp[6 * (GL_P144 / 2)] = (unsigned short)(vv[it].w & 0xffffu); vp[7 * (GL_P144 / 2)] = (unsigned short)(vv[it].w >> 16); }
        }
        __syncthreads();
        float cs[16]; float run = 0.f;
#pragma unroll
        for (int i = 0; i < 16; ++i) { const LAS f32x4* gp = (const LAS f32x4*)(lds + GL_GA + (16 * tg + i) * 64); float x = bia;
#pragma unroll
            for (int q4 = 0; q4 < 4; ++q4) { const f32x4 g = gp[q4]; x += g.x * wa[4 * q4] + g.y * wa[4 * q4 + 1] + g.z * wa[4 * q4 + 2] + g.w * wa[4 * q4 + 3]; }
            const float ls = fminf(x, 0.f) - __logf(1.f + __expf(-fabsf(x)));
            run += ls * (1.f / 16.f); cs[i] = run; if ((i & 3) == 3) __builtin_amdgcn_sched_barrier(0); }
        ((LAS float*)(lds + GL_TOT))[tg * 128 + kcol] = run;
        __syncthreads();
        float off = 0.f, bend = 0.f;
#pragma unroll
        for (int g = 0; g < 4; ++g) { const float tt = ((LAS float*)(lds + GL_TOT))[g * 128 + kcol]; off += (g < tg) ? tt : 0.f; bend += tt; }
        if (tg == 0) ((LAS float*)(lds + GL_DV))[kcol] = __expf(bend);
        bsum += bend;
        { unsigned kh[8];
#pragma unroll
            for (int i = 0; i < 16; i += 2) { const float b0 = off + cs[i], b1 = off + cs[i + 1];
                const float k0 = bf2f(*(const LAS unsigned short*)(lds + GL_KR + (16 * tg + i) * GL_P272 + kcol * 2)), k1 = bf2f(*(const LAS unsigned short*)(lds + GL_KR + (16 * tg + i + 1) * GL_P272 + kcol * 2));
                kh[i >> 1] = pk2(k0 * __expf(bend - b0), k1 * __expf(bend - b1));
                if (FULL) { const float q0 = bf2f(*(const LAS unsigned short*)(lds + GL_QR + (16 * tg + i) * GL_P272 + kcol * 2)), q1 = bf2f(*(const LAS unsigned short*)(lds + GL_QR + (16 * tg + i + 1) * GL_P272 + kcol * 2));
                    *(LAS unsigned short*)(lds + GL_QT + (16 * tg + i) * GL_P272 + kcol * 2) = f2bf(q0 * __expf(b0) * QSCALE);
                    *(LAS unsigned short*)(lds + GL_QT + (16 * tg + i + 1) * GL_P272 + kcol * 2) = f2bf(q1 * __expf(b1) * QSCALE);
                    *(LAS unsigned short*)(lds + GL_KT + (16 * tg + i) * GL_P272 + kcol * 2) = f2bf(k0 * __expf(-b0));
                    *(LAS unsigned short*)(lds + GL_KT + (16 * tg + i + 1) * GL_P272 + kcol * 2) = f2bf(k1 * __expf(-b1)); } }
            LAS u32x4* kp = (LAS u32x4*)(lds + GL_KH + kcol * GL_P144 + tg * 32);
            kp[0] = (u32x4){kh[0], kh[1], kh[2], kh[3]}; kp[1] = (u32x4){kh[4], kh[5], kh[6], kh[7]}; }
        __syncthreads();
        f32x4 oacc[4][2];
        if (FULL) {
#pragma unroll
            for (int ti = 0; ti < 2; ++ti) { const int idx = 2 * wid + ti, tt = idx >> 2, st = idx & 3; f32x4 c = {0.f, 0.f, 0.f, 0.f};
                if (st <= tt) {
#pragma unroll
                    for (int ks = 0; ks < 4; ++ks) { const bf16x8 af = *(const LAS bf16x8*)(lds + GL_QT + (16 * tt + l15) * GL_P272 + (8 * h4 + 32 * ks) * 2);
                        const bf16x8 bfr = *(const LAS bf16x8*)(lds + GL_KT + (16 * st + l15) * GL_P272 + (8 * h4 + 32 * ks) * 2); c = mfma16(af, bfr, c); } }
#pragma unroll
                for (int r = 0; r < 4; ++r) { const int t = 16 * tt + 4 * h4 + r, s = 16 * st + l15;
                    *(LAS unsigned short*)(lds + GL_AM + t * GL_P144 + s * 2) = f2bf((t >= s) ? c[r] : 0.f); } }
#pragma unroll
            for (int tt = 0; tt < 4; ++tt)
#pragma unroll
                for (int vt = 0; vt < 2; ++vt) oacc[tt][vt] = (f32x4){0.f, 0.f, 0.f, 0.f};
#pragma unroll
            for (int ks = 0; ks < 4; ++ks) {
                bf16x8 sb[2];
#pragma unroll
                for (int vt = 0; vt < 2; ++vt) { const u32x4 w = {pk2(S[2 * ks][vt][0], S[2 * ks][vt][1]), pk2(S[2 * ks][vt][2], S[2 * ks][vt][3]), pk2(S[2 * ks + 1][vt][0], S[2 * ks + 1][vt][1]), pk2(S[2 * ks + 1][vt][2], S[2 * ks + 1][vt][3])};
                    sb[vt] = __builtin_bit_cast(bf16x8, w); }
#pragma unroll
                for (int tt = 0; tt < 4; ++tt) { const LAS unsigned char* qp = lds + GL_QT + (16 * tt + l15) * GL_P272 + (32 * ks + 4 * h4) * 2;
                    const u32x2 lo = *(const LAS u32x2*)qp, hi = *(const LAS u32x2*)(qp + 32); const u32x4 w = {lo.x, lo.y, hi.x, hi.y}; const bf16x8 qa = __builtin_bit_cast(bf16x8, w);
#pragma unroll
                    for (int vt = 0; vt < 2; ++vt) oacc[tt][vt] = mfma16(qa, sb[vt], oacc[tt][vt]); } }
            __syncthreads();
#pragma unroll
            for (int ks = 0; ks < 2; ++ks) {
                bf16x8 vb[2];
#pragma unroll
                for (int vt = 0; vt < 2; ++vt) vb[vt] = *(const LAS bf16x8*)(lds + GL_VT + (32 * wid + 16 * vt + l15) * GL_P144 + (32 * ks + 8 * h4) * 2);
#pragma unroll
                for (int tt = 0; tt < 4; ++tt) { const bf16x8 aa = *(const LAS bf16x8*)(lds + GL_AM + (16 * tt + l15) * GL_P144 + (32 * ks + 8 * h4) * 2);
#pragma unroll
                    for (int vt = 0; vt < 2; ++vt) oacc[tt][vt] = mfma16(aa, vb[vt], oacc[tt][vt]); } }
        }
#pragma unroll
        for (int kt = 0; kt < 8; ++kt) { const f32x4 d4 = *(const LAS f32x4*)(lds + GL_DV + (16 * kt + 4 * h4) * 4);
#pragma unroll
            for (int vt = 0; vt < 2; ++vt) S[kt][vt] = S[kt][vt] * d4; }
#pragma unroll
        for (int ks = 0; ks < 2; ++ks) {
            bf16x8 vb[2];
#pragma unroll
            for (int vt = 0; vt < 2; ++vt) vb[vt] = *(const LAS bf16x8*)(lds + GL_VT + (32 * wid + 16 * vt + l15) * GL_P144 + (32 * ks + 8 * h4) * 2);
#pragma unroll
            for (int kt = 0; kt < 8; ++kt) { const bf16x8 ka = *(const LAS bf16x8*)(lds + GL_KH + (16 * kt + l15) * GL_P144 + (32 * ks + 8 * h4) * 2);
#pragma unroll
                for (int vt = 0; vt < 2; ++vt) S[kt][vt] = mfma16(ka, vb[vt], S[kt][vt]); } }
        if (FULL) {
#pragma unroll
            for (int tt = 0; tt < 4; ++tt)
#pragma unroll
                for (int r = 0; r < 4; ++r) { float ss = oacc[tt][0][r] * oacc[tt][0][r] + oacc[tt][1][r] * oacc[tt][1][r];
                    ss += __shfl_xor(ss, 1); ss += __shfl_xor(ss, 2); ss += __shfl_xor(ss, 4); ss += __shfl_xor(ss, 8);
                    if (l15 == 0) ((LAS float*)(lds + GL_SSQ))[wid * 64 + 16 * tt + 4 * h4 + r] = ss; }
            __syncthreads();
            if (tid < 64) { float tot = 0.f;
#pragma unroll
                for (int w = 0; w < 8; ++w) tot += ((LAS float*)(lds + GL_SSQ))[w * 64 + tid];
                ((LAS float*)(lds + GL_RINV))[tid] = rsqrtf(tot * (1.f / 256.f) + RMS_EPS); }
            __syncthreads();
#pragma unroll
            for (int tt = 0; tt < 4; ++tt)
#pragma unroll
                for (int r = 0; r < 4; ++r) { const int t = 16 * tt + 4 * h4 + r; const float ri = ((LAS float*)(lds + GL_RINV))[t];
#pragma unroll
                    for (int vt = 0; vt < 2; ++vt) *(LAS unsigned short*)(lds + GL_QT + t * 528 + (32 * wid + 16 * vt + l15) * 2) = f2bf(oacc[tt][vt][r] * ri); }
            __syncthreads();
            {
                const bf16_t* GR = (const bf16_t*)(ws + WS_GR); bf16_t* U = (bf16_t*)(ws + WS_H);
#pragma unroll
                for (int it = 0; it < 4; ++it) { const unsigned c = tid + 512 * it, t = c >> 5, c8 = (c & 31) * 8; const unsigned col = hh * 256 + c8;
                    const u32x4 ov = *(const LAS u32x4*)(lds + GL_QT + t * 528 + c8 * 2); const u32x4 gr = *(const u32x4*)(GR + ((crow32 + t) * 1024u + col));
                    const f32x4 g0 = *(const f32x4*)(C.in[12] + col), g1 = *(const f32x4*)(C.in[12] + col + 4);
                    u32x4 w;
                    w.x = pk2(__uint_as_float(ov.x << 16) * g0.x * __uint_as_float(gr.x << 16), __uint_as_float(ov.x & 0xffff0000u) * g0.y * __uint_as_float(gr.x & 0xffff0000u));
                    w.y = pk2(__uint_as_float(ov.y << 16) * g0.z * __uint_as_float(gr.y << 16), __uint_as_float(ov.y & 0xffff0000u) * g0.w * __uint_as_float(gr.y & 0xffff0000u));
                    w.z = pk2(__uint_as_float(ov.z << 16) * g1.x * __uint_as_float(gr.z << 16), __uint_as_float(ov.z & 0xffff0000u) * g1.y * __uint_as_float(gr.z & 0xffff0000u));
                    w.w = pk2(__uint_as_float(ov.w << 16) * g1.z * __uint_as_float(gr.w << 16), __uint_as_float(ov.w & 0xffff0000u) * g1.w * __uint_as_float(gr.w & 0xffff0000u));
                    *(u32x4*)(U + ((size_t)(crow32 + t) * DM + col)) = w; }
            }
        }
        __syncthreads();
    }
    if (!FULL) {
        float* sl = (float*)(ws + WS_SLOC) + (size_t)item * 32768;
        unsigned sbase = (unsigned)((4 * ((tid0 & 63) >> 4)) * 256 + 32 * (tid0 >> 6) + (tid0 & 15)); asm volatile("" : "+v"(sbase));
#pragma unroll
        for (int kt = 0; kt < 8; ++kt)
#pragma unroll
            for (int vt = 0; vt < 2; ++vt)
#pragma unroll
                for (int r = 0; r < 4; ++r) sl[sbase + (unsigned)((16 * kt + r) * 256 + 16 * vt)] = S[kt][vt][r];
        if (tid0 < 128) ((float*)(ws + WS_GLAD))[item * 128 + tid0] = __expf(bsum);
    }
}
__device__ __forceinline__ void gla_scan(const Ctx& C) {
    unsigned char* ws = C.ws;
    const int g = C.vcu * NTHR + C.tid;
    if (g >= 131072) return;
    const int bh = g >> 14, rem = g & 16383, dk = rem >> 7, dv = (rem & 127) * 2;
    const float* sl = (const float*)(ws + WS_SLOC) + (size_t)bh * 32 * 32768 + dk * 256 + dv;
    float* ss = (float*)(ws + WS_SSTART) + (size_t)bh * 32 * 32768 + dk * 256 + dv;
    const float* dd = (const float*)(ws + WS_GLAD) + bh * 32 * 128 + dk;
    f32x2 loc[32]; float d[32];
#pragma unroll
    for (int s = 0; s < 32; ++s) { loc[s] = *(const f32x2*)(sl + (size_t)s * 32768); d[s] = dd[s * 128]; }
    f32x2 S = {0.f, 0.f};
#pragma unroll
    for (int s = 0; s < 32; ++s) { *(f32x2*)(ss + (size_t)s * 32768) = S; S = S * d[s] + loc[s]; }
    *(f32x2*)(C.out + OFF_GLAP + (size_t)bh * 32768 + dk * 256 + dv) = S;
}

__device__ __forceinline__ void dec_gla_item(const Ctx& C, int item) {
    LAS float* L = (LAS float*)C.lds;
    unsigned char* ws = C.ws; const int tid = C.tid, s = item >> 2, hh = item & 3; const long row = MP + s;
    if (tid < 128) { const float* ga = (const float*)(ws + WS_GA) + row * 16; float x = C.in[11][hh * 128 + tid];
#pragma unroll
        for (int r = 0; r < 16; ++r) x += ga[r] * C.in[10][r * 512 + hh * 128 + tid];
        const float ls = fminf(x, 0.f) - __logf(1.f + __expf(-fabsf(x)));
        L[tid] = __expf(ls * (1.f / 16.f));
        L[128 + tid] = bf2f(((const bf16_t*)(ws + WS_GQ))[row * 512 + hh * 128 + tid]) * QSCALE;
        L[256 + tid] = bf2f(((const bf16_t*)(ws + WS_GK))[row * 512 + hh * 128 + tid]); }
    __syncthreads();
    const int dv = tid & 255, half = tid >> 8;
    const float v = bf2f(((const bf16_t*)(ws + WS_GV))[row * 1024 + hh * 256 + dv]);
    const float* sp = C.in[3] + ((size_t)(s * 4 + hh) * 128 + half * 64) * 256 + dv; float* op = C.out + OFF_GLAS + ((size_t)(s * 4 + hh) * 128 + half * 64) * 256 + dv;
    float o = 0.f;
#pragma unroll 8
    for (int i = 0; i < 64; ++i) { const int dk = half * 64 + i; const float sn = L[dk] * sp[(size_t)i * 256] + L[256 + dk] * v; op[(size_t)i * 256] = sn; o += L[128 + dk] * sn; }
    L[384 + tid] = o;
    __syncthreads();
    float ot = 0.f, ss = 0.f;
    if (tid < 256) { ot = L[384 + tid] + L[384 + 256 + tid]; ss = ot * ot; }
    ss = wave_sum(ss);
    if (C.lane == 0) L[896 + C.wave] = ss;
    __syncthreads();
    if (tid < 256) { const float tot = L[896] + L[897] + L[898] + L[899]; const float ri = rsqrtf(tot * (1.f / 256.f) + RMS_EPS); const int col = hh * 256 + tid;
        ((bf16_t*)(ws + WS_H))[row * DM + col] = f2bf(ot * ri * C.in[12][col] * bf2f(((const bf16_t*)(ws + WS_GR))[row * 1024 + col])); }
    __syncthreads();
}
struct WaveAttn { float sc[7]; };
__device__ __forceinline__ float dot_reduce(float q1, float q2, float k1, float k2) { return wave_sum(q1 * k1 + q2 * k2); }
__device__ __forceinline__ void dec_swa_item(const Ctx& C, int item) {
    unsigned char* ws = C.ws; const int lane = C.lane, s = item >> 2, j = item & 3; const long row = MP + s;
    float sc[7];
#pragma unroll
    for (int i = 0; i < 7; ++i) sc[i] = -1e30f;
    float q1[3], q2[3], kn1[3], kn2[3], vn1[3], vn2[3];
#pragma unroll
    for (int g = 0; g < 3; ++g) {
        const int hg = g * 4 + j;
        const unsigned qq = *(const unsigned*)((const bf16_t*)(ws + WS_SQ) + row * 1536 + hg * 128 + 2 * lane);
        const unsigned kk = *(const unsigned*)((const bf16_t*)(ws + WS_SK) + row * 1536 + hg * 128 + 2 * lane);
        q1[g] = __uint_as_float(qq << 16); q2[g] = __uint_as_float(qq & 0xffff0000u); kn1[g] = __uint_as_float(kk << 16); kn2[g] = __uint_as_float(kk & 0xffff0000u);
        vn1[g] = bf2f(((const bf16_t*)(ws + WS_SV))[row * 1536 + hg * 128 + lane]); vn2[g] = bf2f(((const bf16_t*)(ws + WS_SV))[row * 1536 + hg * 128 + 64 + lane]);
    }
#pragma unroll
    for (int g = 0; g < 3; ++g) {
        const int W = 128 << (2 * g), dil = 1 << (2 * g);
        const float* cb = C.in[4 + g] + (size_t)s * W * 1024 + j * 128;
        { const float d = dot_reduce(q1[g], q2[g], kn1[g], kn2[g]); const int ki = g * 129;
#pragma unroll
          for (int sl = 0; sl < 7; ++sl) if ((ki >> 6) == sl && (ki & 63) == lane) sc[sl] = d; }
#pragma unroll 1
        for (int m0 = 1; m0 <= 128; m0 += 8) {
            float k1[8], k2[8];
#pragma unroll
            for (int u = 0; u < 8; ++u) { const float* kr = cb + (size_t)(W - dil * (m0 + u)) * 1024; k1[u] = kr[lane]; k2[u] = kr[64 + lane]; }
#pragma unroll
            for (int u = 0; u < 8; ++u) { const float d = dot_reduce(q1[g], q2[g], k1[u], k2[u]); const int ki = g * 129 + m0 + u;
#pragma unroll
                for (int sl = 0; sl < 7; ++sl) if ((ki >> 6) == sl && (ki & 63) == lane) sc[sl] = d; }
        }
    }
    float mx = -1e30f;
#pragma unroll
    for (int sl = 0; sl < 7; ++sl) mx = fmaxf(mx, sc[sl]);
    mx = wave_max(mx);
    float den = 0.f;
#pragma unroll
    for (int sl = 0; sl < 7; ++sl) { sc[sl] = (sc[sl] > -1e29f) ? __expf(sc[sl] - mx) : 0.f; den += sc[sl]; }
    den = wave_sum(den);
    float o1 = 0.f, o2 = 0.f;
#pragma unroll
    for (int g = 0; g < 3; ++g) {
        const int W = 128 << (2 * g), dil = 1 << (2 * g);
        const float* cb = C.in[4 + g] + (size_t)s * W * 1024 + 512 + j * 128;
        { const int ki = g * 129; float p = 0.f;
#pragma unroll
          for (int sl = 0; sl < 7; ++sl) if ((ki >> 6) == sl) p = __shfl(sc[sl], ki & 63);
          o1 += p * vn1[g]; o2 += p * vn2[g]; }
#pragma unroll 1
        for (int m0 = 1; m0 <= 128; m0 += 8) {
            float v1[8], v2[8];
#pragma unroll
            for (int u = 0; u < 8; ++u) { const float* vr = cb + (size_t)(W - dil * (m0 + u)) * 1024; v1[u] = vr[lane]; v2[u] = vr[64 + lane]; }
#pragma unroll
            for (int u = 0; u < 8; ++u) { const int ki = g * 129 + m0 + u; float p = 0.f;
#pragma unroll
                for (int sl = 0; sl < 7; ++sl) if ((ki >> 6) == sl) p = __shfl(sc[sl], ki & 63);
                o1 += p * v1[u]; o2 += p * v2[u]; }
        }
    }
    const float ri = __fdividef(1.f, den);
    const bf16_t* SR = (const bf16_t*)(ws + WS_SR) + row * 512 + j * 128; bf16_t* U = (bf16_t*)(ws + WS_H) + row * DM + 1024 + j * 128;
    U[lane] = f2bf(o1 * ri * bf2f(SR[lane])); U[64 + lane] = f2bf(o2 * ri * bf2f(SR[64 + lane]));
}
__device__ __forceinline__ void dec_mem_item(const Ctx& C, int item) {
    unsigned char* ws = C.ws; const int lane = C.lane, s = item >> 2, hh = item & 3; const long row = MP + s;
    const bf16_t* MQ = (const bf16_t*)(ws + WS_MQ) + row * 512 + hh * 128;
    const float q1 = bf2f(MQ[lane]), q2 = bf2f(MQ[64 + lane]);
    const float* cb = C.in[7] + (size_t)s * 256 * 1024 + hh * 128;
    float sc[4];
#pragma unroll
    for (int i = 0; i < 4; ++i) sc[i] = -1e30f;
#pragma unroll 1
    for (int m0 = 0; m0 < 256; m0 += 8) {
        float k1[8], k2[8];
#pragma unroll
        for (int u = 0; u < 8; ++u) { const float* kr = cb + (size_t)(m0 + u) * 1024; k1[u] = kr[lane]; k2[u] = kr[64 + lane]; }
#pragma unroll
        for (int u = 0; u < 8; ++u) { const float d = dot_reduce(q1, q2, k1[u], k2[u]); const int ki = m0 + u;
#pragma unroll
            for (int sl = 0; sl < 4; ++sl) if ((ki >> 6) == sl && (ki & 63) == lane) sc[sl] = d; }
    }
    float mx = fmaxf(fmaxf(sc[0], sc[1]), fmaxf(sc[2], sc[3])); mx = wave_max(mx);
    float den = 0.f;
#pragma unroll
    for (int sl = 0; sl < 4; ++sl) { sc[sl] = __expf(sc[sl] - mx); den += sc[sl]; }
    den = wave_sum(den);
    float o1 = 0.f, o2 = 0.f;
#pragma unroll 1
    for (int m0 = 0; m0 < 256; m0 += 8) {
        float v1[8], v2[8];
#pragma unroll
        for (int u = 0; u < 8; ++u) { const float* vr = cb + 512 + (size_t)(m0 + u) * 1024; v1[u] = vr[lane]; v2[u] = vr[64 + lane]; }
#pragma unroll
        for (int u = 0; u < 8; ++u) { const int ki = m0 + u; float p = 0.f;
#pragma unroll
            for (int sl = 0; sl < 4; ++sl) if ((ki >> 6) == sl) p = __shfl(sc[sl], ki & 63);
            o1 += p * v1[u]; o2 += p * v2[u]; }
    }
    const float ri = __fdividef(1.f, den);
    const bf16_t* MR = (const bf16_t*)(ws + WS_MR) + row * 512 + hh * 128; bf16_t* U = (bf16_t*)(ws + WS_H) + row * DM + 1536 + hh * 128;
    U[lane] = f2bf(o1 * ri * bf2f(MR[lane])); U[64 + lane] = f2bf(o2 * ri * bf2f(MR[64 + lane]));
}
__device__ __forceinline__ void p2_cache_copy(const Ctx& C) {
    const int sub = C.tid >> 8, t4 = C.tid & 255;
    constexpr int R0 = 32 * 127, R1 = 32 * 511, R2 = 32 * 2047, RT = R0 + R1 + R2;
    static_assert(RT % 8 == 0, "row groups");
    for (int rg = C.vcu * 2 + sub; rg < RT / 8; rg += C.G * 2) {
        f32x4 v[8]; f32x4* dp[8];
#pragma unroll
        for (int u = 0; u < 8; ++u) {
            int r = rg * 8 + u, g, W;
            if (r < R0) { g = 0; W = 128; } else if (r < R0 + R1) { r -= R0; g = 1; W = 512; } else { r -= R0 + R1; g = 2; W = 2048; }
            const int s = r / (W - 1), i = r % (W - 1);
            const f32x4* src = (const f32x4*)((g == 0 ? C.in[4] : g == 1 ? C.in[5] : C.in[6]) + ((size_t)s * W + i + 1) * 1024);
            dp[u] = (f32x4*)(C.out + (g == 0 ? OFF_SWS0 : g == 1 ? OFF_SWS1 : OFF_SWS2) + ((size_t)s * W + i) * 1024) + t4;
            v[u] = __builtin_nontemporal_load(src + t4);
        }
#pragma unroll
        for (int u = 0; u < 8; ++u) __builtin_nontemporal_store(v[u], dp[u]);
    }
}
__device__ __forceinline__ void p3_swa_combine(const Ctx& C) {
    unsigned char* ws = C.ws;
    const bf16_t* OB = (const bf16_t*)(ws + WS_OB); const float* LSE = (const float*)(ws + WS_LSE); const bf16_t* SR = (const bf16_t*)(ws + WS_SR); bf16_t* U = (bf16_t*)(ws + WS_H);
    for (int i = C.vcu * NTHR + C.tid; i < MP * 64; i += C.G * NTHR) {
        const int row = i >> 6, c8 = (i & 63) * 8, jh = c8 >> 7;
        const float l0 = LSE[(size_t)row * 4 + jh], l1 = LSE[(size_t)MP * 4 + (size_t)row * 4 + jh], l2 = LSE[(size_t)2 * MP * 4 + (size_t)row * 4 + jh];
        const float mx = fmaxf(l0, fmaxf(l1, l2)); float w0 = __expf(l0 - mx), w1 = __expf(l1 - mx), w2 = __expf(l2 - mx); const float ri = __fdividef(1.f, w0 + w1 + w2); w0 *= ri; w1 *= ri; w2 *= ri;
        const u32x4 a = *(const u32x4*)(OB + (size_t)row * 512 + c8), b = *(const u32x4*)(OB + (size_t)MP * 512 + (size_t)row * 512 + c8), c = *(const u32x4*)(OB + (size_t)2 * MP * 512 + (size_t)row * 512 + c8);
        const u32x4 g = *(const u32x4*)(SR + (size_t)row * 512 + c8);
        u32x4 o;
#define CMB(f) { const float lo = (w0 * __uint_as_float(a.f << 16) + w1 * __uint_as_float(b.f << 16) + w2 * __uint_as_float(c.f << 16)) * __uint_as_float(g.f << 16); \
                 const float hi = (w0 * __uint_as_float(a.f & 0xffff0000u) + w1 * __uint_as_float(b.f & 0xffff0000u) + w2 * __uint_as_float(c.f & 0xffff0000u)) * __uint_as_float(g.f & 0xffff0000u); o.f = pk2(lo, hi); }
        CMB(x) CMB(y) CMB(z) CMB(w)
#undef CMB
        *(u32x4*)(U + (size_t)row * DM + 1024 + c8) = o;
    }
}
__device__ __forceinline__ void p7_final_norm(const Ctx& C) {
    const float* rowss = (const float*)(C.ws + WS_ROWSS); const f32x4* gf = (const f32x4*)C.in[19] + C.lane;
    const int gw = C.vcu * NWAVES + C.wave, NGW = C.G * NWAVES;
    for (int r = gw; r < MP + MS; r += NGW) {
        float ss = (C.lane < 32) ? rowss[(size_t)r * 32 + C.lane] : 0.f; ss = wave_sum(ss);
        const float ri = rsqrtf(ss * (1.f / DM) + RMS_EPS);
        f32x4* y = (f32x4*)((r < MP) ? C.out + OFF_YP + (size_t)r * DM : C.out + OFF_YS + (size_t)(r - MP) * DM) + C.lane;
        f32x4 v[8];
#pragma unroll
        for (int j = 0; j < 8; ++j) v[j] = y[64 * j];
#pragma unroll
        for (int j = 0; j < 8; ++j) y[64 * j] = v[j] * ri * gf[64 * j];
    }
}

#ifndef MK_N_LAUNCHES
#define MK_N_LAUNCHES 1
#endif
constexpr int N_PHASES = 8;
__global__ void __launch_bounds__(NTHR, 2) fwd_kernel(Params P) {
    extern __shared__ __attribute__((aligned(16))) unsigned char lds_raw[];
    Ctx C;
    C.lds = (LAS unsigned char*)lds_raw;
    C.tid = threadIdx.x; C.lane = C.tid & 63; C.wave = __builtin_amdgcn_readfirstlane(C.tid >> 6);
    C.G = gridDim.x; { const int bx = blockIdx.x; C.vcu = (C.G % 8 == 0) ? (bx % 8) * (C.G / 8) + bx / 8 : bx; }
    C.in = P.in; C.out = P.out; C.ws = P.ws;
    volatile LAS unsigned* MISC = (volatile LAS unsigned*)(C.lds + MISC_OFF);
    if (C.tid < 64) MISC[C.tid] = 0u;
    __syncthreads();
    const int lo = P.ph_lo, hi = P.ph_hi;
    XcdBarrier bar; bar.bar = (unsigned*)(C.ws + WS_CTL) + CW_BAR; bar.x = 0; bar.st = nullptr;
    if (hi - lo > 1) bar = xcd_barrier_post((unsigned*)(C.ws + WS_CTL) + CW_BAR, MISC + 8);
#ifndef PH_MASK
#define PH_MASK 0xFF
#endif
#define IN(k) (((PH_MASK >> (k)) & 1) && lo <= (k) && (k) < hi)
#define SEAM(k) do { if (IN(k) && IN((k) + 1)) xcd_barrier(bar); FRESH(); } while (0)
#define FRESH() do { int t_ = threadIdx.x; asm volatile("" : "+v"(t_)); C.tid = t_; C.lane = t_ & 63; C.wave = __builtin_amdgcn_readfirstlane(t_ >> 6); } while (0)

    if (IN(0)) { p0_prep(C); }
    SEAM(0);
    if (IN(1)) {
        { pg8::Gemm g{(const bf16_t*)(C.ws + WS_H), (const bf16_t*)(C.ws + WS_WTIN), MT, NIN, DM}; pg8::StaticOrder S; S.init(MT, NIN, C.G, (int)blockIdx.x);
          EpiIn E{C.ws, C.out};
          pg8::gemm_phase<EpiIn, pg8::StaticOrder, true, true>(C.lds, g, S, E); }
        { pg8::Gemm g{(const bf16_t*)(C.ws + WS_MEMH), (const bf16_t*)(C.ws + WS_WTMEM), 512, 1024, DM}; ShiftOrder S; S.init2(512, 1024, C.G, (int)blockIdx.x, C.G / 2);
          EpiMem E{C.out + OFF_MEMKV, (bf16_t*)(C.ws + WS_MKV)};
          pg8::gemm_phase<EpiMem, ShiftOrder, true, true>(C.lds, g, S, E); }
    }
    SEAM(1);
    if (IN(2)) {
#ifndef P2_MASK
#define P2_MASK 0xFF
#endif
        if (P2_MASK & 1) for (int it = C.vcu; it < 256; it += C.G) gla_item<false>(C, it);
        if (P2_MASK & 2) p2_attention(C);
        if (P2_MASK & 4) for (int it = C.vcu; it < 128; it += C.G) dec_gla_item(C, it);
        { const int gw = ((C.vcu + C.G / 2) % C.G) * NWAVES + C.wave, NGW = C.G * NWAVES;
          for (int it = gw; it < 256; it += NGW) { if (it < 128) { if (P2_MASK & 8) dec_swa_item(C, it); } else { if (P2_MASK & 16) dec_mem_item(C, it - 128); } } }
        if (P2_MASK & 32) p2_cache_copy(C);
    }
    SEAM(2);
    if (IN(3)) { gla_scan(C); p3_swa_combine(C); }
    SEAM(3);
    if (IN(4)) { for (int it = C.vcu; it < 256; it += C.G) gla_item<true>(C, it); }
    SEAM(4);
    if (IN(5)) {
        pg8::Gemm g{(const bf16_t*)(C.ws + WS_H), (const bf16_t*)(C.ws + WS_WTMID), MT, DM, DM}; pg8::StaticOrder S; S.init(MT, DM, C.G, (int)blockIdx.x);
        EpiMid E{(const bf16_t*)(C.ws + WS_GT), (bf16_t*)(C.ws + WS_MERGED)};
        pg8::gemm_phase<EpiMid, pg8::StaticOrder, true, true>(C.lds, g, S, E);
    }
    SEAM(5);
    if (IN(6)) {
        pg8::Gemm g{(const bf16_t*)(C.ws + WS_MERGED), (const bf16_t*)(C.ws + WS_WTOUT), MT, DM, DM}; pg8::StaticOrder S; S.init(MT, DM, C.G, (int)blockIdx.x);
        EpiOut E{C.in[0], C.in[1], C.out, (float*)(C.ws + WS_ROWSS)};
        pg8::gemm_phase<EpiOut, pg8::StaticOrder, true, true>(C.lds, g, S, E);
    }
    SEAM(6);
    if (IN(7)) { p7_final_norm(C); }
#undef IN
#undef SEAM
}

extern "C" void kernel_launch(void* const* d_in, const int* in_sizes, int n_in, void* d_out, int out_size, void* d_ws, size_t ws_size, hipStream_t stream) {
    static int grid = 0;
    if (grid == 0) {
        if (n_in != 20 || in_sizes[0] != MP * DM || (size_t)out_size != OUT_TOTAL || ws_size < WS_END) {
            fprintf(stderr, "kernel_launch: unexpected shapes: n_in %d in0 %d out %d ws %zu (need %zu); nothing launched\n", n_in, n_in > 0 ? in_sizes[0] : -1, out_size, ws_size, (size_t)WS_END); grid = -1; return; }
        int dev = 0, cus = 0, per_cu = 0;
        if (hipGetDevice(&dev) != hipSuccess || hipDeviceGetAttribute(&cus, hipDeviceAttributeMultiprocessorCount, dev) != hipSuccess) { fprintf(stderr, "kernel_launch: device query failed\n"); grid = -1; return; }
        if (hipFuncSetAttribute((const void*)fwd_kernel, hipFuncAttributeMaxDynamicSharedMemorySize, LDS_BYTES) != hipSuccess) { fprintf(stderr, "kernel_launch: hipFuncSetAttribute failed\n"); grid = -1; return; }
        if (hipOccupancyMaxActiveBlocksPerMultiprocessor(&per_cu, (const void*)fwd_kernel, NTHR, LDS_BYTES) != hipSuccess || per_cu < 1) { fprintf(stderr, "kernel_launch: occupancy query says %d workgroups per CU\n", per_cu); per_cu = 1; }
        (void)hipGetLastError();
        grid = cus;
        fprintf(stderr, "kernel_launch: grid %d (occupancy query %d per CU)\n", grid, per_cu);
    }
    if (grid < 0) return;
    if (hipMemsetAsync((char*)d_ws + WS_CTL, 0, CTL_ZERO_BYTES, stream) != hipSuccess) { fprintf(stderr, "kernel_launch: memset failed\n"); return; }
    Params p{};
    for (int i = 0; i < 20; ++i) p.in[i] = (const float*)d_in[i];
    p.out = (float*)d_out; p.ws = (unsigned char*)d_ws;
#if MK_N_LAUNCHES == 1
    p.ph_lo = 0; p.ph_hi = N_PHASES;
    hipLaunchKernelGGL(fwd_kernel, dim3(grid), dim3(NTHR), LDS_BYTES, stream, p);
#else
    for (int k = 0; k < N_PHASES; ++k) { p.ph_lo = k; p.ph_hi = k + 1; hipLaunchKernelGGL(fwd_kernel, dim3(grid), dim3(NTHR), LDS_BYTES, stream, p); }
#endif
    const hipError_t le = hipPeekAtLastError();
    if (le != hipSuccess) fprintf(stderr, "kernel_launch: launch failed: %s\n", hipGetErrorName(le));
}
```

Before: 2.206 ms.

## Rework prep transpose, V layouts with ds_read_tr, decode attention, skinny GEMMs, cache copy overlap

Several independent changes land together. The weight transpose now uses 64-column tiles with batched loads. Attention and GLA now store V row-major and read it with ds_read_tr16 transpose loads instead of scattered 16-bit LDS stores. Decode sliding-window attention is split across all 8 waves of a block with an LDS log-sum-exp combine, and part of the cache copy moves into phase 1 on idle workgroups. The 32 decode rows get dedicated skinny MFMA GEMMs so the big tiled GEMMs only cover prompt rows, with extra row sum-of-squares storage, a probe launch mode and a second barrier slot added.

```diff
diff --git a/kernel.hip b/kernel.hip
--- a/kernel.hip
+++ b/kernel.hip
@@ -292,15 +292,20 @@
 }
 template <bool MAPPED>
 __device__ __forceinline__ void p0_transpose_item(const float* W, int Nsrc, int nblk, bf16_t* WT, int ldk, int col_off, LAS float* scr, int item, int lane) {
-    const int kb = item / nblk, nb = item % nblk, k0 = 64 * kb, n0 = 32 * nb;
-    const int nn = n0 + (lane & 31); const int sc = MAPPED ? win_srccol(nn) : nn;
-#pragma unroll 8
-    for (int i = 0; i < 32; ++i) { const int kk = 2 * i + (lane >> 5); scr[kk * 33 + (lane & 31)] = (sc >= 0) ? W[(size_t)(k0 + kk) * Nsrc + sc] : 0.f; }
+    const int kb = item / nblk, nb = item % nblk, k0 = 64 * kb, n0 = 64 * nb;
+    const int nn = n0 + lane; const int sc = MAPPED ? win_srccol(nn) : nn;
+    const float* src = W + (size_t)k0 * Nsrc + (sc >= 0 ? sc : 0);
+#pragma unroll
+    for (int q = 0; q < 4; ++q) { float v[16];
+#pragma unroll
+        for (int i = 0; i < 16; ++i) v[i] = (sc >= 0) ? src[(size_t)(16 * q + i) * Nsrc] : 0.f;
+#pragma unroll
+        for (int i = 0; i < 16; ++i) scr[(16 * q + i) * 65 + lane] = v[i]; }
     LDS_WAIT(); asm volatile("" ::: "memory");
     const int c = lane & 7;
 #pragma unroll
-    for (int j = 0; j < 4; ++j) { const int n = (lane >> 3) + 8 * j; const LAS float* s = scr + (8 * c) * 33 + n;
-        u32x4 o; o.x = pk2(s[0 * 33], s[1 * 33]); o.y = pk2(s[2 * 33], s[3 * 33]); o.z = pk2(s[4 * 33], s[5 * 33]); o.w = pk2(s[6 * 33], s[7 * 33]);
+    for (int j = 0; j < 8; ++j) { const int n = (lane >> 3) + 8 * j; const LAS float* s = scr + (8 * c) * 65 + n;
+        u32x4 o; o.x = pk2(s[0 * 65], s[1 * 65]); o.y = pk2(s[2 * 65], s[3 * 65]); o.z = pk2(s[4 * 65], s[5 * 65]); o.w = pk2(s[6 * 65], s[7 * 65]);
         *(u32x4*)(WT + (size_t)(n0 + n) * ldk + col_off + k0 + 8 * c) = o; }
     LDS_WAIT(); asm volatile("" ::: "memory");
 }
@@ -315,19 +320,19 @@
     for (int j = 0; j < 8; ++j) { const f32x4 gg = gr[64 * j]; u32x2 w; w.x = pk2(v[j].x * r * gg.x, v[j].y * r * gg.y); w.y = pk2(v[j].z * r * gg.z, v[j].w * r * gg.w); o8[64 * j] = w; }
 }
 __device__ __forceinline__ void p0_prep(const Ctx& C) {
-    LAS float* scr = (LAS float*)(C.lds + C.wave * 16384);
+    LAS float* scr = (LAS float*)(C.lds + C.wave * 16640);
     const int gw = C.vcu * NWAVES + C.wave, NGW = C.G * NWAVES, lane = C.lane;
     unsigned char* ws = C.ws;
-    constexpr int I_IN = 32 * (NIN / 32), I_A = 16 * 64, I_B = 8 * 64, I_C = 8 * 64, I_O = 32 * 64, I_M = 32 * 32;
+    constexpr int I_IN = 32 * (NIN / 64), I_A = 16 * 32, I_B = 8 * 32, I_C = 8 * 32, I_O = 32 * 32, I_M = 32 * 16;
     constexpr int NITEMS = I_IN + I_A + I_B + I_C + I_O + I_M;
     for (int it = gw; it < NITEMS; it += NGW) {
         int r = it;
-        if (r < I_IN) { p0_transpose_item<true>(C.in[9], NIN_SRC, NIN / 32, (bf16_t*)(ws + WS_WTIN), DM, 0, scr, r, lane); continue; } r -= I_IN;
-        if (r < I_A) { p0_transpose_item<false>(C.in[15], DM, 64, (bf16_t*)(ws + WS_WTMID), DM, 0, scr, r, lane); continue; } r -= I_A;
-        if (r < I_B) { p0_transpose_item<false>(C.in[16], DM, 64, (bf16_t*)(ws + WS_WTMID), DM, 1024, scr, r, lane); continue; } r -= I_B;
-        if (r < I_C) { p0_transpose_item<false>(C.in[17], DM, 64, (bf16_t*)(ws + WS_WTMID), DM, 1536, scr, r, lane); continue; } r -= I_C;
-        if (r < I_O) { p0_transpose_item<false>(C.in[18], DM, 64, (bf16_t*)(ws + WS_WTOUT), DM, 0, scr, r, lane); continue; } r -= I_O;
-        p0_transpose_item<false>(C.in[14], 1024, 32, (bf16_t*)(ws + WS_WTMEM), DM, 0, scr, r, lane);
+        if (r < I_IN) { p0_transpose_item<true>(C.in[9], NIN_SRC, NIN / 64, (bf16_t*)(ws + WS_WTIN), DM, 0, scr, r, lane); continue; } r -= I_IN;
+        if (r < I_A) { p0_transpose_item<false>(C.in[15], DM, 32, (bf16_t*)(ws + WS_WTMID), DM, 0, scr, r, lane); continue; } r -= I_A;
+        if (r < I_B) { p0_transpose_item<false>(C.in[16], DM, 32, (bf16_t*)(ws + WS_WTMID), DM, 1024, scr, r, lane); continue; } r -= I_B;
+        if (r < I_C) { p0_transpose_item<false>(C.in[17], DM, 32, (bf16_t*)(ws + WS_WTMID), DM, 1536, scr, r, lane); continue; } r -= I_C;
+        if (r < I_O) { p0_transpose_item<false>(C.in[18], DM, 32, (bf16_t*)(ws + WS_WTOUT), DM, 0, scr, r, lane); continue; } r -= I_O;
+        p0_transpose_item<false>(C.in[14], 1024, 16, (bf16_t*)(ws + WS_WTMEM), DM, 0, scr, r, lane);
     }
     bf16_t* H = (bf16_t*)(ws + WS_H);
     for (int m = gw; m < MT + 512; m += NGW) {
@@ -505,7 +510,12 @@
     const bf16_t* k; long kstride; const bf16_t* v; long vstride; int k_first;
     bf16_t* o; long ostride; float* lse; long lstride; const bf16_t* gate; long gstride;
 };
-constexpr int AT_KP = 272, AT_VP = 528, AT_VOFF = 256 * AT_KP;
+constexpr int AT_KP = 272, AT_VP = 288, AT_VOFF = 256 * AT_KP;
+typedef short v4i16 __attribute__((ext_vector_type(4)));
+__device__ __forceinline__ bf16x8 tr_pair(const LAS unsigned char* p0, const LAS unsigned char* p1) {
+    const v4i16 lo = __builtin_amdgcn_ds_read_tr16_b64_v4i16((LAS v4i16*)p0), hi = __builtin_amdgcn_ds_read_tr16_b64_v4i16((LAS v4i16*)p1);
+    return (bf16x8){lo.x, lo.y, lo.z, lo.w, hi.x, hi.y, hi.z, hi.w};
+}
 template <int MODE>
 __device__ __forceinline__ void attn_item(LAS unsigned char* lds, const AttnArgs& a, int tid_in) {
     constexpr int NP = (MODE == 0) ? 5 : 8;
@@ -521,11 +531,7 @@
 #pragma unroll
         for (int it = 0; it < 8; ++it) { const int c = tid + 512 * it, row = c >> 4, ch = c & 15;
             *(LAS u32x4*)(Ks + row * AT_KP + ch * 16) = kv[it];
-            LAS unsigned short* vp = (LAS unsigned short*)(Vt + (ch * 8) * AT_VP + row * 2);
-            vp[0 * (AT_VP / 2)] = (unsigned short)(vv[it].x & 0xffffu); vp[1 * (AT_VP / 2)] = (unsigned short)(vv[it].x >> 16);
-            vp[2 * (AT_VP / 2)] = (unsigned short)(vv[it].y & 0xffffu); vp[3 * (AT_VP / 2)] = (unsigned short)(vv[it].y >> 16);
-            vp[4 * (AT_VP / 2)] = (unsigned short)(vv[it].z & 0xffffu); vp[5 * (AT_VP / 2)] = (unsigned short)(vv[it].z >> 16);
-            vp[6 * (AT_VP / 2)] = (unsigned short)(vv[it].w & 0xffffu); vp[7 * (AT_VP / 2)] = (unsigned short)(vv[it].w >> 16); }
+            *(LAS u32x4*)(Vt + row * AT_VP + ch * 16) = vv[it]; }
     }
     const int jq = 16 * wid + l15;
     bf16x8 qf[4];
@@ -560,9 +566,8 @@
         bf16x8 pf; { const unsigned w0 = pk2(sc[2 * p][0], sc[2 * p][1]), w1 = pk2(sc[2 * p][2], sc[2 * p][3]), w2 = pk2(sc[2 * p + 1][0], sc[2 * p + 1][1]), w3 = pk2(sc[2 * p + 1][2], sc[2 * p + 1][3]);
             const u32x4 w = {w0, w1, w2, w3}; pf = __builtin_bit_cast(bf16x8, w); }
 #pragma unroll
-        for (int nb = 0; nb < 8; ++nb) { const LAS unsigned char* vp = Vt + (16 * nb + l15) * AT_VP + (16 * kb0 + 32 * p + 4 * h) * 2;
-            const u32x2 lo = *(const LAS u32x2*)vp, hi = *(const LAS u32x2*)(vp + 32); const u32x4 w = {lo.x, lo.y, hi.x, hi.y};
-            oa[nb] = mfma16(__builtin_bit_cast(bf16x8, w), pf, oa[nb]); }
+        for (int nb = 0; nb < 8; ++nb) { const LAS unsigned char* vp = Vt + (16 * kb0 + 32 * p + 4 * h + (l15 >> 2)) * AT_VP + (16 * nb + 4 * (l15 & 3)) * 2;
+            oa[nb] = mfma16(tr_pair(vp, vp + 16 * AT_VP), pf, oa[nb]); }
     }
     const float rinv = __fdividef(1.f, den);
     bf16_t* op = a.o + (unsigned)(jq * (int)a.ostride + 4 * h);
@@ -606,7 +611,7 @@
 }
 
 constexpr int GL_QT = 0, GL_KT = 17408, GL_KH = 34816, GL_VT = 53248, GL_AM = 90112, GL_GA = 99328, GL_TOT = 103424, GL_DV = 105472, GL_SSQ = 105984, GL_RINV = 108032, GL_KR = 108288, GL_QR = 125696;
-constexpr int GL_P272 = 272, GL_P144 = 144;
+constexpr int GL_P272 = 272, GL_P144 = 144, GL_VP = 544;
 template <bool FULL>
 __device__ __forceinline__ void gla_item(const Ctx& C, int item) {
     LAS unsigned char* lds = C.lds; unsigned char* ws = C.ws;
@@ -654,12 +659,7 @@
             for (int it = 0; it < 2; ++it) { const unsigned c = tid + 512 * it, s = c >> 4, cc = c & 15; *(LAS u32x4*)(lds + GL_KR + s * GL_P272 + cc * 16) = kk2[it];
                 if (FULL) *(LAS u32x4*)(lds + GL_QR + s * GL_P272 + cc * 16) = qq2[it]; }
 #pragma unroll
-            for (int it = 0; it < 4; ++it) { const int c = tid + 512 * it, s = c >> 5, cc = c & 31;
-                LAS unsigned short* vp = (LAS unsigned short*)(lds + GL_VT + (cc * 8) * GL_P144 + s * 2);
-                vp[0 * (GL_P144 / 2)] = (unsigned short)(vv[it].x & 0xffffu); vp[1 * (GL_P144 / 2)] = (unsigned short)(vv[it].x >> 16);
-                vp[2 * (GL_P144 / 2)] = (unsigned short)(vv[it].y & 0xffffu); vp[3 * (GL_P144 / 2)] = (unsigned short)(vv[it].y >> 16);
-                vp[4 * (GL_P144 / 2)] = (unsigned short)(vv[it].z & 0xffffu); vp[5 * (GL_P144 / 2)] = (unsigned short)(vv[it].z >> 16);
-                vp[6 * (GL_P144 / 2)] = (unsigned short)(vv[it].w & 0xffffu); vp[7 * (GL_P144 / 2)] = (unsigned short)(vv[it].w >> 16); }
+            for (int it = 0; it < 4; ++it) { const int c = tid + 512 * it, s = c >> 5, cc = c & 31; *(LAS u32x4*)(lds + GL_VT + s * GL_VP + cc * 16) = vv[it]; }
         }
         __syncthreads();
         float cs[16]; float run = 0.f;
@@ -720,9 +720,10 @@
             for (int ks = 0; ks < 2; ++ks) {
                 bf16x8 vb[2];
 #pragma unroll
-                for (int vt = 0; vt < 2; ++vt) vb[vt] = *(const LAS bf16x8*)(lds + GL_VT + (32 * wid + 16 * vt + l15) * GL_P144 + (32 * ks + 8 * h4) * 2);
-#pragma unroll
-                for (int tt = 0; tt < 4; ++tt) { const bf16x8 aa = *(const LAS bf16x8*)(lds + GL_AM + (16 * tt + l15) * GL_P144 + (32 * ks + 8 * h4) * 2);
+                for (int vt = 0; vt < 2; ++vt) { const LAS unsigned char* vp = lds + GL_VT + (32 * ks + 4 * h4 + (l15 >> 2)) * GL_VP + (32 * wid + 16 * vt + 4 * (l15 & 3)) * 2; vb[vt] = tr_pair(vp, vp + 16 * GL_VP); }
+#pragma unroll
+                for (int tt = 0; tt < 4; ++tt) { const LAS unsigned char* ap = lds + GL_AM + (16 * tt + l15) * GL_P144 + (32 * ks + 4 * h4) * 2;
+                    const u32x2 lo = *(const LAS u32x2*)ap, hi = *(const LAS u32x2*)(ap + 32); const u32x4 w = {lo.x, lo.y, hi.x, hi.y}; const bf16x8 aa = __builtin_bit_cast(bf16x8, w);
 #pragma unroll
                     for (int vt = 0; vt < 2; ++vt) oacc[tt][vt] = mfma16(aa, vb[vt], oacc[tt][vt]); } }
         }
@@ -734,9 +735,10 @@
         for (int ks = 0; ks < 2; ++ks) {
             bf16x8 vb[2];
 #pragma unroll
-            for (int vt = 0; vt < 2; ++vt) vb[vt] = *(const LAS bf16x8*)(lds + GL_VT + (32 * wid + 16 * vt + l15) * GL_P144 + (32 * ks + 8 * h4) * 2);
-#pragma unroll
-            for (int kt = 0; kt < 8; ++kt) { const bf16x8 ka = *(const LAS bf16x8*)(lds + GL_KH + (16 * kt + l15) * GL_P144 + (32 * ks + 8 * h4) * 2);
+            for (int vt = 0; vt < 2; ++vt) { const LAS unsigned char* vp = lds + GL_VT + (32 * ks + 4 * h4 + (l15 >> 2)) * GL_VP + (32 * wid + 16 * vt + 4 * (l15 & 3)) * 2; vb[vt] = tr_pair(vp, vp + 16 * GL_VP); }
+#pragma unroll
+            for (int kt = 0; kt < 8; ++kt) { const LAS unsigned char* kp = lds + GL_KH + (16 * kt + l15) * GL_P144 + (32 * ks + 4 * h4) * 2;
+                const u32x2 lo = *(const LAS u32x2*)kp, hi = *(const LAS u32x2*)(kp + 32); const u32x4 w = {lo.x, lo.y, hi.x, hi.y}; const bf16x8 ka = __builtin_bit_cast(bf16x8, w);
 #pragma unroll
                 for (int vt = 0; vt < 2; ++vt) S[kt][vt] = mfma16(ka, vb[vt], S[kt][vt]); } }
         if (FULL) {
@@ -819,7 +821,7 @@
     const float v = bf2f(((const bf16_t*)(ws + WS_GV))[row * 1024 + hh * 256 + dv]);
     const float* sp = C.in[3] + ((size_t)(s * 4 + hh) * 128 + half * 64) * 256 + dv; float* op = C.out + OFF_GLAS + ((size_t)(s * 4 + hh) * 128 + half * 64) * 256 + dv;
     float o = 0.f;
-#pragma unroll 8
+#pragma unroll 32
     for (int i = 0; i < 64; ++i) { const int dk = half * 64 + i; const float sn = L[dk] * sp[(size_t)i * 256] + L[256 + dk] * v; op[(size_t)i * 256] = sn; o += L[128 + dk] * sn; }
     L[384 + tid] = o;
     __syncthreads();
@@ -832,117 +834,86 @@
         ((bf16_t*)(ws + WS_H))[row * DM + col] = f2bf(ot * ri * C.in[12][col] * bf2f(((const bf16_t*)(ws + WS_GR))[row * 1024 + col])); }
     __syncthreads();
 }
-struct WaveAttn { float sc[7]; };
 __device__ __forceinline__ float dot_reduce(float q1, float q2, float k1, float k2) { return wave_sum(q1 * k1 + q2 * k2); }
-__device__ __forceinline__ void dec_swa_item(const Ctx& C, int item) {
-    unsigned char* ws = C.ws; const int lane = C.lane, s = item >> 2, j = item & 3; const long row = MP + s;
-    float sc[7];
-#pragma unroll
-    for (int i = 0; i < 7; ++i) sc[i] = -1e30f;
-    float q1[3], q2[3], kn1[3], kn2[3], vn1[3], vn2[3];
-#pragma unroll
-    for (int g = 0; g < 3; ++g) {
-        const int hg = g * 4 + j;
-        const unsigned qq = *(const unsigned*)((const bf16_t*)(ws + WS_SQ) + row * 1536 + hg * 128 + 2 * lane);
-        const unsigned kk = *(const unsigned*)((const bf16_t*)(ws + WS_SK) + row * 1536 + hg * 128 + 2 * lane);
-        q1[g] = __uint_as_float(qq << 16); q2[g] = __uint_as_float(qq & 0xffff0000u); kn1[g] = __uint_as_float(kk << 16); kn2[g] = __uint_as_float(kk & 0xffff0000u);
-        vn1[g] = bf2f(((const bf16_t*)(ws + WS_SV))[row * 1536 + hg * 128 + lane]); vn2[g] = bf2f(((const bf16_t*)(ws + WS_SV))[row * 1536 + hg * 128 + 64 + lane]);
-    }
+__device__ __forceinline__ void dec_combine(LAS float* L, int tid, const bf16_t* gate, bf16_t* U) {
+    __syncthreads();
+    if (tid < 128) { float M = -1e30f;
+#pragma unroll
+        for (int w = 0; w < 8; ++w) M = fmaxf(M, L[w * 130 + 128]);
+        float D = 0.f, O = 0.f;
+#pragma unroll
+        for (int w = 0; w < 8; ++w) { const float f = __expf(L[w * 130 + 128] - M); D += L[w * 130 + 129] * f; O += L[w * 130 + tid] * f; }
+        U[tid] = f2bf(__fdividef(O, D) * bf2f(gate[tid])); }
+    __syncthreads();
+}
+__device__ __forceinline__ void dec_swa_block(const Ctx& C, int item) {
+    unsigned char* ws = C.ws; LAS float* L = (LAS float*)C.lds; const int lane = C.lane, w = C.wave, s = item >> 2, j = item & 3; const long row = MP + s;
+    float q1[3], q2[3];
+#pragma unroll
+    for (int g = 0; g < 3; ++g) { const unsigned qq = *(const unsigned*)((const bf16_t*)(ws + WS_SQ) + row * 1536 + (g * 4 + j) * 128 + 2 * lane);
+        q1[g] = __uint_as_float(qq << 16); q2[g] = __uint_as_float(qq & 0xffff0000u); }
+    float sc = -1e30f;
 #pragma unroll
     for (int g = 0; g < 3; ++g) {
         const int W = 128 << (2 * g), dil = 1 << (2 * g);
-        const float* cb = C.in[4 + g] + (size_t)s * W * 1024 + j * 128;
-        { const float d = dot_reduce(q1[g], q2[g], kn1[g], kn2[g]); const int ki = g * 129;
-#pragma unroll
-          for (int sl = 0; sl < 7; ++sl) if ((ki >> 6) == sl && (ki & 63) == lane) sc[sl] = d; }
-#pragma unroll 1
-        for (int m0 = 1; m0 <= 128; m0 += 8) {
-            float k1[8], k2[8];
-#pragma unroll
-            for (int u = 0; u < 8; ++u) { const float* kr = cb + (size_t)(W - dil * (m0 + u)) * 1024; k1[u] = kr[lane]; k2[u] = kr[64 + lane]; }
-#pragma unroll
-            for (int u = 0; u < 8; ++u) { const float d = dot_reduce(q1[g], q2[g], k1[u], k2[u]); const int ki = g * 129 + m0 + u;
-#pragma unroll
-                for (int sl = 0; sl < 7; ++sl) if ((ki >> 6) == sl && (ki & 63) == lane) sc[sl] = d; }
-        }
-    }
-    float mx = -1e30f;
-#pragma unroll
-    for (int sl = 0; sl < 7; ++sl) mx = fmaxf(mx, sc[sl]);
-    mx = wave_max(mx);
-    float den = 0.f;
-#pragma unroll
-    for (int sl = 0; sl < 7; ++sl) { sc[sl] = (sc[sl] > -1e29f) ? __expf(sc[sl] - mx) : 0.f; den += sc[sl]; }
-    den = wave_sum(den);
+        const float* cb = C.in[4 + g] + (size_t)s * W * 1024 + j * 128 + (size_t)(W - dil * (16 * w + 1)) * 1024 + lane;
+        float k1[16], k2[16];
+#pragma unroll
+        for (int u = 0; u < 16; ++u) { k1[u] = __builtin_nontemporal_load(cb - (size_t)(dil * u) * 1024); k2[u] = __builtin_nontemporal_load(cb - (size_t)(dil * u) * 1024 + 64); }
+#pragma unroll
+        for (int u = 0; u < 16; ++u) { const float d = dot_reduce(q1[g], q2[g], k1[u], k2[u]); if (lane == g * 16 + u) sc = d; }
+    }
+    float vn1 = 0.f, vn2 = 0.f;
+    if (w < 3) { const int hg = w * 4 + j; const unsigned kk = *(const unsigned*)((const bf16_t*)(ws + WS_SK) + row * 1536 + hg * 128 + 2 * lane);
+        const float qa = (w == 0) ? q1[0] : (w == 1) ? q1[1] : q1[2], qb = (w == 0) ? q2[0] : (w == 1) ? q2[1] : q2[2];
+        const float d = dot_reduce(qa, qb, __uint_as_float(kk << 16), __uint_as_float(kk & 0xffff0000u)); if (lane == 48) sc = d;
+        vn1 = bf2f(((const bf16_t*)(ws + WS_SV))[row * 1536 + hg * 128 + lane]); vn2 = bf2f(((const bf16_t*)(ws + WS_SV))[row * 1536 + hg * 128 + 64 + lane]); }
+    const float mx = wave_max(sc); const float p = (sc > -1e29f) ? __expf(sc - mx) : 0.f; const float den = wave_sum(p);
     float o1 = 0.f, o2 = 0.f;
 #pragma unroll
     for (int g = 0; g < 3; ++g) {
         const int W = 128 << (2 * g), dil = 1 << (2 * g);
-        const float* cb = C.in[4 + g] + (size_t)s * W * 1024 + 512 + j * 128;
-        { const int ki = g * 129; float p = 0.f;
-#pragma unroll
-          for (int sl = 0; sl < 7; ++sl) if ((ki >> 6) == sl) p = __shfl(sc[sl], ki & 63);
-          o1 += p * vn1[g]; o2 += p * vn2[g]; }
-#pragma unroll 1
-        for (int m0 = 1; m0 <= 128; m0 += 8) {
-            float v1[8], v2[8];
-#pragma unroll
-            for (int u = 0; u < 8; ++u) { const float* vr = cb + (size_t)(W - dil * (m0 + u)) * 1024; v1[u] = vr[lane]; v2[u] = vr[64 + lane]; }
-#pragma unroll
-            for (int u = 0; u < 8; ++u) { const int ki = g * 129 + m0 + u; float p = 0.f;
-#pragma unroll
-                for (int sl = 0; sl < 7; ++sl) if ((ki >> 6) == sl) p = __shfl(sc[sl], ki & 63);
-                o1 += p * v1[u]; o2 += p * v2[u]; }
-        }
-    }
-    const float ri = __fdividef(1.f, den);
-    const bf16_t* SR = (const bf16_t*)(ws + WS_SR) + row * 512 + j * 128; bf16_t* U = (bf16_t*)(ws + WS_H) + row * DM + 1024 + j * 128;
-    U[lane] = f2bf(o1 * ri * bf2f(SR[lane])); U[64 + lane] = f2bf(o2 * ri * bf2f(SR[64 + lane]));
-}
-__device__ __forceinline__ void dec_mem_item(const Ctx& C, int item) {
-    unsigned char* ws = C.ws; const int lane = C.lane, s = item >> 2, hh = item & 3; const long row = MP + s;
+        const float* cb = C.in[4 + g] + (size_t)s * W * 1024 + 512 + j * 128 + (size_t)(W - dil * (16 * w + 1)) * 1024 + lane;
+        float v1[16], v2[16];
+#pragma unroll
+        for (int u = 0; u < 16; ++u) { v1[u] = __builtin_nontemporal_load(cb - (size_t)(dil * u) * 1024); v2[u] = __builtin_nontemporal_load(cb - (size_t)(dil * u) * 1024 + 64); }
+#pragma unroll
+        for (int u = 0; u < 16; ++u) { const float pu = __shfl(p, g * 16 + u); o1 += pu * v1[u]; o2 += pu * v2[u]; }
+    }
+    { const float pu = __shfl(p, 48); o1 += pu * vn1; o2 += pu * vn2; }
+    L[w * 130 + lane] = o1; L[w * 130 + 64 + lane] = o2; if (lane == 0) { L[w * 130 + 128] = mx; L[w * 130 + 129] = den; }
+    dec_combine(L, C.tid, (const bf16_t*)(ws + WS_SR) + row * 512 + j * 128, (bf16_t*)(ws + WS_H) + row * DM + 1024 + j * 128);
+}
+__device__ __forceinline__ void dec_mem_block(const Ctx& C, int item) {
+    unsigned char* ws = C.ws; LAS float* L = (LAS float*)C.lds; const int lane = C.lane, w = C.wave, s = item >> 2, hh = item & 3; const long row = MP + s;
     const bf16_t* MQ = (const bf16_t*)(ws + WS_MQ) + row * 512 + hh * 128;
     const float q1 = bf2f(MQ[lane]), q2 = bf2f(MQ[64 + lane]);
-    const float* cb = C.in[7] + (size_t)s * 256 * 1024 + hh * 128;
-    float sc[4];
-#pragma unroll
-    for (int i = 0; i < 4; ++i) sc[i] = -1e30f;
-#pragma unroll 1
-    for (int m0 = 0; m0 < 256; m0 += 8) {
-        float k1[8], k2[8];
-#pragma unroll
-        for (int u = 0; u < 8; ++u) { const float* kr = cb + (size_t)(m0 + u) * 1024; k1[u] = kr[lane]; k2[u] = kr[64 + lane]; }
-#pragma unroll
-        for (int u = 0; u < 8; ++u) { const float d = dot_reduce(q1, q2, k1[u], k2[u]); const int ki = m0 + u;
-#pragma unroll
-            for (int sl = 0; sl < 4; ++sl) if ((ki >> 6) == sl && (ki & 63) == lane) sc[sl] = d; }
-    }
-    float mx = fmaxf(fmaxf(sc[0], sc[1]), fmaxf(sc[2], sc[3])); mx = wave_max(mx);
-    float den = 0.f;
-#pragma unroll
-    for (int sl = 0; sl < 4; ++sl) { sc[sl] = __expf(sc[sl] - mx); den += sc[sl]; }
-    den = wave_sum(den);
+    const float* cb = C.in[7] + (size_t)s * 256 * 1024 + hh * 128 + (size_t)(32 * w) * 1024 + lane;
+    float sc = -1e30f;
+#pragma unroll
+    for (int it = 0; it < 2; ++it) { float k1[16], k2[16];
+#pragma unroll
+        for (int u = 0; u < 16; ++u) { k1[u] = __builtin_nontemporal_load(cb + (size_t)(16 * it + u) * 1024); k2[u] = __builtin_nontemporal_load(cb + (size_t)(16 * it + u) * 1024 + 64); }
+#pragma unroll
+        for (int u = 0; u < 16; ++u) { const float d = dot_reduce(q1, q2, k1[u], k2[u]); if (lane == 16 * it + u) sc = d; } }
+    const float mx = wave_max(sc); const float p = (sc > -1e29f) ? __expf(sc - mx) : 0.f; const float den = wave_sum(p);
     float o1 = 0.f, o2 = 0.f;
-#pragma unroll 1
-    for (int m0 = 0; m0 < 256; m0 += 8) {
-        float v1[8], v2[8];
-#pragma unroll
-        for (int u = 0; u < 8; ++u) { const float* vr = cb + 512 + (size_t)(m0 + u) * 1024; v1[u] = vr[lane]; v2[u] = vr[64 + lane]; }
-#pragma unroll
-        for (int u = 0; u < 8; ++u) { const int ki = m0 + u; float p = 0.f;
-#pragma unroll
-            for (int sl = 0; sl < 4; ++sl) if ((ki >> 6) == sl) p = __shfl(sc[sl], ki & 63);
-            o1 += p * v1[u]; o2 += p * v2[u]; }
-    }
-    const float ri = __fdividef(1.f, den);
-    const bf16_t* MR = (const bf16_t*)(ws + WS_MR) + row * 512 + hh * 128; bf16_t* U = (bf16_t*)(ws + WS_H) + row * DM + 1536 + hh * 128;
-    U[lane] = f2bf(o1 * ri * bf2f(MR[lane])); U[64 + lane] = f2bf(o2 * ri * bf2f(MR[64 + lane]));
-}
-__device__ __forceinline__ void p2_cache_copy(const Ctx& C) {
+#pragma unroll
+    for (int it = 0; it < 2; ++it) { float v1[16], v2[16];
+#pragma unroll
+        for (int u = 0; u < 16; ++u) { v1[u] = __builtin_nontemporal_load(cb + 512 + (size_t)(16 * it + u) * 1024); v2[u] = __builtin_nontemporal_load(cb + 512 + (size_t)(16 * it + u) * 1024 + 64); }
+#pragma unroll
+        for (int u = 0; u < 16; ++u) { const float pu = __shfl(p, 16 * it + u); o1 += pu * v1[u]; o2 += pu * v2[u]; } }
+    L[w * 130 + lane] = o1; L[w * 130 + 64 + lane] = o2; if (lane == 0) { L[w * 130 + 128] = mx; L[w * 130 + 129] = den; }
+    dec_combine(L, C.tid, (const bf16_t*)(ws + WS_MR) + row * 512 + hh * 128, (bf16_t*)(ws + WS_H) + row * DM + 1536 + hh * 128);
+}
+constexpr int CP_RT = 32 * (127 + 511 + 2047);
+constexpr int CP_NG = CP_RT / 8;
+static_assert(CP_RT % 8 == 0, "row groups");
+__device__ __forceinline__ void cache_copy(const Ctx& C, int g0, int g1, int worker, int nworkers) {
     const int sub = C.tid >> 8, t4 = C.tid & 255;
-    constexpr int R0 = 32 * 127, R1 = 32 * 511, R2 = 32 * 2047, RT = R0 + R1 + R2;
-    static_assert(RT % 8 == 0, "row groups");
-    for (int rg = C.vcu * 2 + sub; rg < RT / 8; rg += C.G * 2) {
+    constexpr int R0 = 32 * 127, R1 = 32 * 511;
+    for (int rg = g0 + worker * 2 + sub; rg < g1; rg += nworkers * 2) {
         f32x4 v[8]; f32x4* dp[8];
 #pragma unroll
         for (int u = 0; u < 8; ++u) {
@@ -974,11 +945,50 @@
         *(u32x4*)(U + (size_t)row * DM + 1024 + c8) = o;
     }
 }
+constexpr size_t WS_ROWSS_S = WS_ROWSS + 2621440;
+__device__ __forceinline__ void skinny_partial(LAS float* L, const bf16_t* A, const bf16_t* Bt, int n0, int w, int lane) {
+    const int h = lane >> 4, l15 = lane & 15;
+    f32x4 acc[2] = {{0.f, 0.f, 0.f, 0.f}, {0.f, 0.f, 0.f, 0.f}};
+    const bf16_t* ap = A + (size_t)(MP + l15) * DM + 256 * w + 8 * h; const bf16_t* bp = Bt + (size_t)(n0 + l15) * DM + 256 * w + 8 * h;
+    bf16x8 a0[8], a1[8], b[8];
+#pragma unroll
+    for (int ks = 0; ks < 8; ++ks) { a0[ks] = *(const bf16x8*)(ap + 32 * ks); a1[ks] = *(const bf16x8*)(ap + 16 * DM + 32 * ks); b[ks] = *(const bf16x8*)(bp + 32 * ks); }
+#pragma unroll
+    for (int ks = 0; ks < 8; ++ks) { acc[0] = mfma16(a0[ks], b[ks], acc[0]); acc[1] = mfma16(a1[ks], b[ks], acc[1]); }
+#pragma unroll
+    for (int rt = 0; rt < 2; ++rt)
+#pragma unroll
+        for (int r = 0; r < 4; ++r) L[w * 512 + (16 * rt + 4 * h + r) * 16 + l15] = acc[rt][r];
+}
+__device__ __forceinline__ void skinny_mid_item(const Ctx& C, int item) {
+    LAS float* L = (LAS float*)C.lds; unsigned char* ws = C.ws; const int n0 = 16 * item, tid = C.tid;
+    skinny_partial(L, (const bf16_t*)(ws + WS_H), (const bf16_t*)(ws + WS_WTMID), n0, C.wave, C.lane);
+    __syncthreads();
+    { const int row = tid >> 4, col = tid & 15; const float ya = (L[tid] + L[512 + tid]) + (L[1024 + tid] + L[1536 + tid]), yb = L[2048 + tid] + L[2560 + tid], yc = L[3072 + tid] + L[3584 + tid];
+      const bf16_t* gp = (const bf16_t*)(ws + WS_GT) + (size_t)(MP + row) * 6144 + n0 + col;
+      ((bf16_t*)(ws + WS_MERGED))[(size_t)(MP + row) * DM + n0 + col] = f2bf(bf2f(gp[0]) * ya + bf2f(gp[2048]) * yb + bf2f(gp[4096]) * yc); }
+    __syncthreads();
+}
+__device__ __forceinline__ void skinny_out_item(const Ctx& C, int item) {
+    LAS float* L = (LAS float*)C.lds; unsigned char* ws = C.ws; const int n0 = 16 * item, tid = C.tid;
+    skinny_partial(L, (const bf16_t*)(ws + WS_MERGED), (const bf16_t*)(ws + WS_WTOUT), n0, C.wave, C.lane);
+    __syncthreads();
+    { const int row = tid >> 4, col = tid & 15; float y = 0.f;
+#pragma unroll
+      for (int w = 0; w < 8; ++w) y += L[w * 512 + tid];
+      const float v = C.in[1][(size_t)row * DM + n0 + col] + y; C.out[OFF_YS + (size_t)row * DM + n0 + col] = v;
+      float ss = v * v; ss += __shfl_xor(ss, 1); ss += __shfl_xor(ss, 2); ss += __shfl_xor(ss, 4); ss += __shfl_xor(ss, 8);
+      if (col == 0) ((float*)(ws + WS_ROWSS_S))[row * 128 + item] = ss; }
+    __syncthreads();
+}
 __device__ __forceinline__ void p7_final_norm(const Ctx& C) {
     const float* rowss = (const float*)(C.ws + WS_ROWSS); const f32x4* gf = (const f32x4*)C.in[19] + C.lane;
     const int gw = C.vcu * NWAVES + C.wave, NGW = C.G * NWAVES;
     for (int r = gw; r < MP + MS; r += NGW) {
-        float ss = (C.lane < 32) ? rowss[(size_t)r * 32 + C.lane] : 0.f; ss = wave_sum(ss);
+        float ss;
+        if (r < MP) ss = (C.lane < 32) ? rowss[(size_t)r * 32 + C.lane] : 0.f;
+        else { const float* rs = (const float*)(C.ws + WS_ROWSS_S) + (r - MP) * 128; ss = rs[C.lane] + rs[64 + C.lane]; }
+        ss = wave_sum(ss);
         const float ri = rsqrtf(ss * (1.f / DM) + RMS_EPS);
         f32x4* y = (f32x4*)((r < MP) ? C.out + OFF_YP + (size_t)r * DM : C.out + OFF_YS + (size_t)(r - MP) * DM) + C.lane;
         f32x4 v[8];
@@ -993,6 +1003,7 @@
 #define MK_N_LAUNCHES 1
 #endif
 constexpr int N_PHASES = 8;
+constexpr int CP_G1 = 123 * 36;
 __global__ void __launch_bounds__(NTHR, 2) fwd_kernel(Params P) {
     extern __shared__ __attribute__((aligned(16))) unsigned char lds_raw[];
     Ctx C;
@@ -1004,8 +1015,9 @@
     if (C.tid < 64) MISC[C.tid] = 0u;
     __syncthreads();
     const int lo = P.ph_lo, hi = P.ph_hi;
-    XcdBarrier bar; bar.bar = (unsigned*)(C.ws + WS_CTL) + CW_BAR; bar.x = 0; bar.st = nullptr;
-    if (hi - lo > 1) bar = xcd_barrier_post((unsigned*)(C.ws + WS_CTL) + CW_BAR, MISC + 8);
+    unsigned* barw = (unsigned*)(C.ws + WS_CTL) + CW_BAR + (lo == 0 ? 0 : XCD_BAR_WORDS);
+    XcdBarrier bar; bar.bar = barw; bar.x = 0; bar.st = nullptr;
+    if (hi - lo > 1) bar = xcd_barrier_post(barw, MISC + 8);
 #ifndef PH_MASK
 #define PH_MASK 0xFF
 #endif
@@ -1022,6 +1034,8 @@
         { pg8::Gemm g{(const bf16_t*)(C.ws + WS_MEMH), (const bf16_t*)(C.ws + WS_WTMEM), 512, 1024, DM}; ShiftOrder S; S.init2(512, 1024, C.G, (int)blockIdx.x, C.G / 2);
           EpiMem E{C.out + OFF_MEMKV, (bf16_t*)(C.ws + WS_MKV)};
           pg8::gemm_phase<EpiMem, ShiftOrder, true, true>(C.lds, g, S, E); }
+        { const int c = (int)blockIdx.x, first = (MT / 256) * (NIN / 256) - 15 * C.G;
+          if (C.G == 256 && c >= first && !(c >= 128 && c < 136)) { const int wk = (c < 128) ? c - first : c - first - 8; cache_copy(C, 0, CP_G1, wk, 256 - first - 8); } }
     }
     SEAM(1);
     if (IN(2)) {
@@ -1031,9 +1045,8 @@
         if (P2_MASK & 1) for (int it = C.vcu; it < 256; it += C.G) gla_item<false>(C, it);
         if (P2_MASK & 2) p2_attention(C);
         if (P2_MASK & 4) for (int it = C.vcu; it < 128; it += C.G) dec_gla_item(C, it);
-        { const int gw = ((C.vcu + C.G / 2) % C.G) * NWAVES + C.wave, NGW = C.G * NWAVES;
-          for (int it = gw; it < 256; it += NGW) { if (it < 128) { if (P2_MASK & 8) dec_swa_item(C, it); } else { if (P2_MASK & 16) dec_mem_item(C, it - 128); } } }
-        if (P2_MASK & 32) p2_cache_copy(C);
+        for (int it = (C.vcu + C.G / 2) % C.G; it < 256; it += C.G) { if (it < 128) { if (P2_MASK & 8) dec_swa_block(C, it); } else { if (P2_MASK & 16) dec_mem_block(C, it - 128); } }
+        if (P2_MASK & 32) cache_copy(C, CP_G1, CP_NG, C.vcu, C.G);
     }
     SEAM(2);
     if (IN(3)) { gla_scan(C); p3_swa_combine(C); }
@@ -1041,13 +1054,15 @@
     if (IN(4)) { for (int it = C.vcu; it < 256; it += C.G) gla_item<true>(C, it); }
     SEAM(4);
     if (IN(5)) {
-        pg8::Gemm g{(const bf16_t*)(C.ws + WS_H), (const bf16_t*)(C.ws + WS_WTMID), MT, DM, DM}; pg8::StaticOrder S; S.init(MT, DM, C.G, (int)blockIdx.x);
+        for (int it = C.vcu; it < 128; it += C.G) skinny_mid_item(C, it);
+        pg8::Gemm g{(const bf16_t*)(C.ws + WS_H), (const bf16_t*)(C.ws + WS_WTMID), MP, DM, DM}; pg8::StaticOrder S; S.init(MP, DM, C.G, (int)blockIdx.x);
         EpiMid E{(const bf16_t*)(C.ws + WS_GT), (bf16_t*)(C.ws + WS_MERGED)};
         pg8::gemm_phase<EpiMid, pg8::StaticOrder, true, true>(C.lds, g, S, E);
     }
     SEAM(5);
     if (IN(6)) {
-        pg8::Gemm g{(const bf16_t*)(C.ws + WS_MERGED), (const bf16_t*)(C.ws + WS_WTOUT), MT, DM, DM}; pg8::StaticOrder S; S.init(MT, DM, C.G, (int)blockIdx.x);
+        for (int it = C.vcu; it < 128; it += C.G) skinny_out_item(C, it);
+        pg8::Gemm g{(const bf16_t*)(C.ws + WS_MERGED), (const bf16_t*)(C.ws + WS_WTOUT), MP, DM, DM}; pg8::StaticOrder S; S.init(MP, DM, C.G, (int)blockIdx.x);
         EpiOut E{C.in[0], C.in[1], C.out, (float*)(C.ws + WS_ROWSS)};
         pg8::gemm_phase<EpiOut, pg8::StaticOrder, true, true>(C.lds, g, S, E);
     }
@@ -1075,7 +1090,10 @@
     Params p{};
     for (int i = 0; i < 20; ++i) p.in[i] = (const float*)d_in[i];
     p.out = (float*)d_out; p.ws = (unsigned char*)d_ws;
-#if MK_N_LAUNCHES == 1
+#if defined(MK_PROBE)
+    p.ph_lo = 0; p.ph_hi = MK_PROBE + 1; hipLaunchKernelGGL(fwd_kernel, dim3(grid), dim3(NTHR), LDS_BYTES, stream, p);
+    p.ph_lo = MK_PROBE; p.ph_hi = N_PHASES; hipLaunchKernelGGL(fwd_kernel, dim3(grid), dim3(NTHR), LDS_BYTES, stream, p);
+#elif MK_N_LAUNCHES == 1
     p.ph_lo = 0; p.ph_hi = N_PHASES;
     hipLaunchKernelGGL(fwd_kernel, dim3(grid), dim3(NTHR), LDS_BYTES, stream, p);
 #else
```

Measured after the change: 1.901 ms. 13.8% less time.
